# Kernel tuning notes

Measured on AMD Instinct MI355X. Metric: run time of the kernel, lower is better.

Reference implementation:

```python
"""Hybrid decoder trunk: 2 layers of a macaron block with parallel head groups.

Per layer (pre-RMSNorm everywhere, plain residual adds):
  x += 1/2 * SwiGLU_1(RMSNorm(x))                         (macaron half-step FFN)
  h  = RMSNorm(x); P = h @ w_in                            (one combined input projection)
       P columns -> [q | k | v | forget logits | GLU value | GLU gate]
       group A: forgetting attention (FoX), 8 heads x 64, causal, swept in 128-query blocks
       group B: Conformer conv module, 512 channels: GLU -> causal depthwise conv (31)
                -> LayerNorm over channels -> swish
  x += concat(RMSNorm_A(attn), RMSNorm_B(conv)) @ w_out   (one output projection)
  x += CrossAttn(RMSNorm(x), RMSNorm(mem))                 (4 heads into 256 memory tokens)
  x += 1/2 * SwiGLU_2(RMSNorm(x))                          (macaron half-step FFN)
final RMSNorm.

Inputs:  x (BATCH, SEQ, D_MODEL) f32, mem (BATCH, 256, D_MODEL) f32, per-layer params stacked on a
         leading DEPTH axis.
Output:  (BATCH, SEQ, D_MODEL).
"""
import math
import jax, jax.numpy as jnp
from jax import lax

D_MODEL = 1024
BATCH = 8
SEQ = 2048
DEPTH = 2

N_MEM = 256
D_MIX = D_MODEL
D_ATTN = D_MIX // 2
D_CONV = D_MIX - D_ATTN
HEAD_DIM = 64
N_ATTN_HEADS = D_ATTN // HEAD_DIM
CONV_WIDTH = 31
Q_BLOCK = 128
N_XATTN_HEADS = 4
XATTN_HEAD_DIM = D_MODEL // N_XATTN_HEADS
D_FF = 2816
D_IN = 3 * D_ATTN + N_ATTN_HEADS + 2 * D_CONV
EPS = 1e-6
NEG_INF = -1e30


def rmsnorm(x, g):
    xf = x.astype(jnp.float32)
    y = xf * lax.rsqrt(jnp.mean(xf * xf, axis=-1, keepdims=True) + EPS)
    return (y * g.astype(jnp.float32)).astype(x.dtype)


def layernorm(x, g, b):
    xf = x.astype(jnp.float32)
    mu = jnp.mean(xf, axis=-1, keepdims=True)
    xc = xf - mu
    y = xc * lax.rsqrt(jnp.mean(xc * xc, axis=-1, keepdims=True) + EPS)
    return (y * g.astype(jnp.float32) + b.astype(jnp.float32)).astype(x.dtype)


def swiglu(h, w_gate, w_up, w_down):
    return (jax.nn.silu(h @ w_gate) * (h @ w_up)) @ w_down


def fox_attention(q, k, v, logf):
    """Forgetting attention. q,k,v: (B,S,H,Dh); logf: (B,S,H) float32 log forget gates.
    logit[t,s] = q_t.k_s / sqrt(Dh) + (c_t - c_s), c = cumsum(log f), s <= t."""
    B, S, H, Dh = q.shape
    scale = 1.0 / math.sqrt(Dh)
    c = jnp.transpose(jnp.cumsum(logf, axis=1), (0, 2, 1))
    outs = []
    for i in range(S // Q_BLOCK):
        q0, q1 = i * Q_BLOCK, (i + 1) * Q_BLOCK
        qb = q[:, q0:q1]
        kb = k[:, :q1]
        vb = v[:, :q1]
        s = jnp.einsum('bqhd,bkhd->bhqk', qb, kb).astype(jnp.float32) * scale
        s = s + c[:, :, q0:q1, None] - c[:, :, None, :q1]
        mask = (q0 + jnp.arange(Q_BLOCK))[:, None] >= jnp.arange(q1)[None, :]
        s = jnp.where(mask[None, None], s, NEG_INF)
        p = jax.nn.softmax(s, axis=-1).astype(v.dtype)
        outs.append(jnp.einsum('bhqk,bkhd->bqhd', p, vb))
    return jnp.concatenate(outs, axis=1)


def causal_depthwise_conv(u, w, b):
    """u: (B,S,C); w: (K,C); b: (C,). Left-padded so position t reads t-K+1..t."""
    C = u.shape[-1]
    kern = w.astype(u.dtype)[:, None, :]
    y = lax.conv_general_dilated(
        u, kern, window_strides=(1,), padding=[(CONV_WIDTH - 1, 0)],
        dimension_numbers=('NWC', 'WIO', 'NWC'), feature_group_count=C)
    return y + b.astype(u.dtype)


def hybrid_mix(h, w_in, b_f, conv_w, conv_b, ln_g, ln_b, attn_g, conv_g, w_out):
    B, S, _ = h.shape
    proj = h @ w_in
    splits = [D_ATTN, 2 * D_ATTN, 3 * D_ATTN, 3 * D_ATTN + N_ATTN_HEADS,
              3 * D_ATTN + N_ATTN_HEADS + D_CONV]
    q, k, v, f_logit, a, g = jnp.split(proj, splits, axis=-1)
    q = q.reshape(B, S, N_ATTN_HEADS, HEAD_DIM)
    k = k.reshape(B, S, N_ATTN_HEADS, HEAD_DIM)
    v = v.reshape(B, S, N_ATTN_HEADS, HEAD_DIM)
    logf = jax.nn.log_sigmoid((f_logit + b_f).astype(jnp.float32))
    attn = fox_attention(q, k, v, logf).reshape(B, S, D_ATTN)
    u = a * jax.nn.sigmoid(g)
    u = causal_depthwise_conv(u, conv_w, conv_b)
    u = jax.nn.silu(layernorm(u, ln_g, ln_b))
    y = jnp.concatenate([rmsnorm(attn, attn_g), rmsnorm(u, conv_g)], axis=-1)
    return y @ w_out


def memory_cross_attention(h, mem_n, w_q, w_kv, w_o):
    B, S, _ = h.shape
    q = (h @ w_q).reshape(B, S, N_XATTN_HEADS, XATTN_HEAD_DIM)
    kv = mem_n @ w_kv
    k, v = jnp.split(kv, 2, axis=-1)
    k = k.reshape(B, -1, N_XATTN_HEADS, XATTN_HEAD_DIM)
    v = v.reshape(B, -1, N_XATTN_HEADS, XATTN_HEAD_DIM)
    s = jnp.einsum('bqhd,bmhd->bhqm', q, k).astype(jnp.float32) / math.sqrt(XATTN_HEAD_DIM)
    p = jax.nn.softmax(s, axis=-1).astype(v.dtype)
    o = jnp.einsum('bhqm,bmhd->bqhd', p, v).reshape(B, S, D_MODEL)
    return o @ w_o


def setup_inputs(seed: int = 0) -> dict:
    key = jax.random.key(seed)
    ks = iter(jax.random.split(key, 32))
    L = DEPTH

    def w(shape, fan_in):
        return jax.random.normal(next(ks), shape, jnp.float32) * (fan_in ** -0.5)

    def gain(shape):
        return 1.0 + 0.02 * jax.random.normal(next(ks), shape, jnp.float32)

    def bias(shape):
        return 0.02 * jax.random.normal(next(ks), shape, jnp.float32)

    return {
        "x": jax.random.normal(next(ks), (BATCH, SEQ, D_MODEL), jnp.float32),
        "mem": jax.random.normal(next(ks), (BATCH, N_MEM, D_MODEL), jnp.float32),
        "ffn1_norm_g": gain((L, D_MODEL)),
        "ffn1_w_gate": w((L, D_MODEL, D_FF), D_MODEL),
        "ffn1_w_up": w((L, D_MODEL, D_FF), D_MODEL),
        "ffn1_w_down": w((L, D_FF, D_MODEL), D_FF),
        "mix_norm_g": gain((L, D_MODEL)),
        "w_in": w((L, D_MODEL, D_IN), D_MODEL),
        "b_f": jax.random.uniform(next(ks), (L, N_ATTN_HEADS), jnp.float32, 1.0, 6.0),
        "conv_w": w((L, CONV_WIDTH, D_CONV), CONV_WIDTH),
        "conv_b": bias((L, D_CONV)),
        "conv_ln_g": gain((L, D_CONV)),
        "conv_ln_b": bias((L, D_CONV)),
        "attn_out_g": gain((L, D_ATTN)),
        "conv_out_g": gain((L, D_CONV)),
        "w_out": w((L, D_MIX, D_MODEL), D_MIX),
        "xattn_norm_g": gain((L, D_MODEL)),
        "mem_norm_g": gain((L, D_MODEL)),
        "xattn_w_q": w((L, D_MODEL, D_MODEL), D_MODEL),
        "xattn_w_kv": w((L, D_MODEL, 2 * D_MODEL), D_MODEL),
        "xattn_w_o": w((L, D_MODEL, D_MODEL), D_MODEL),
        "ffn2_norm_g": gain((L, D_MODEL)),
        "ffn2_w_gate": w((L, D_MODEL, D_FF), D_MODEL),
        "ffn2_w_up": w((L, D_MODEL, D_FF), D_MODEL),
        "ffn2_w_down": w((L, D_FF, D_MODEL), D_FF),
        "final_norm_g": gain((D_MODEL,)),
    }


def reference(x, mem, ffn1_norm_g, ffn1_w_gate, ffn1_w_up, ffn1_w_down, mix_norm_g, w_in, b_f,
              conv_w, conv_b, conv_ln_g, conv_ln_b, attn_out_g, conv_out_g, w_out,
              xattn_norm_g, mem_norm_g, xattn_w_q, xattn_w_kv, xattn_w_o,
              ffn2_norm_g, ffn2_w_gate, ffn2_w_up, ffn2_w_down, final_norm_g):
    for l in range(DEPTH):
        x = x + 0.5 * swiglu(rmsnorm(x, ffn1_norm_g[l]), ffn1_w_gate[l], ffn1_w_up[l], ffn1_w_down[l])
        x = x + hybrid_mix(rmsnorm(x, mix_norm_g[l]), w_in[l], b_f[l], conv_w[l], conv_b[l],
                           conv_ln_g[l], conv_ln_b[l], attn_out_g[l], conv_out_g[l], w_out[l])
        x = x + memory_cross_attention(rmsnorm(x, xattn_norm_g[l]), rmsnorm(mem, mem_norm_g[l]),
                                       xattn_w_q[l], xattn_w_kv[l], xattn_w_o[l])
        x = x + 0.5 * swiglu(rmsnorm(x, ffn2_norm_g[l]), ffn2_w_gate[l], ffn2_w_up[l], ffn2_w_down[l])
    return rmsnorm(x, final_norm_g)
```

## Files before the change

kernel.hip:

```cpp
#include <hip/hip_runtime.h>
#include <cstdio>
#include <cstdint>
template <int X> __device__ __forceinline__ float swz_xor(float v) { return __int_as_float(__builtin_amdgcn_ds_swizzle(__float_as_int(v), (X << 10) | 0x1f)); }
__device__ __forceinline__ float sum_x32(float v) { auto rr = __builtin_amdgcn_permlane32_swap(__float_as_uint(v), __float_as_uint(v), false, false); return __uint_as_float(rr[0]) + __uint_as_float(rr[1]); }
__device__ __forceinline__ float max_x32(float v) { auto rr = __builtin_amdgcn_permlane32_swap(__float_as_uint(v), __float_as_uint(v), false, false); return fmaxf(__uint_as_float(rr[0]), __uint_as_float(rr[1])); }
__device__ __forceinline__ float wave_sum64(float v) { v += swz_xor<1>(v); v += swz_xor<2>(v); v += swz_xor<4>(v); v += swz_xor<8>(v); v += swz_xor<16>(v); return sum_x32(v); }
namespace pg8 {
#define PG8_LAS __attribute__((address_space(3)))
typedef unsigned short bf16_t;
typedef short bf16x8 __attribute__((ext_vector_type(8)));
typedef float f32x4 __attribute__((ext_vector_type(4)));
typedef float f32x2 __attribute__((ext_vector_type(2)));
typedef unsigned u32x4 __attribute__((ext_vector_type(4)));
constexpr int BM = 256, BK = 64, HALF = 128, HTB = HALF * BK * 2  , STAGE_BYTES = 8 * HTB, NXCD = 8, WGM = 8;

__host__ __device__ __forceinline__ int lds_byte(int r, int c) { const int st = (r >> 4) * 2 + (c >> 5), rr = r & 15, cc = c & 31, ob = rr * 64 + cc * 2; return st * 1024 + (ob ^ (((ob >> 9) & 1) << 5)); }
__host__ __device__ __forceinline__ void stage_rc(int b, int& R, int& C) { const int st = b / 1024, sb = b % 1024, swz = sb ^ (((sb >> 9) & 1) << 5); R = (st >> 1) * 16 + swz / 64; C = (st & 1) * 32 + (swz % 64) / 2; }
__host__ __device__ __forceinline__ int perm32(int rho) { const int n = rho >> 4, i = rho & 15; return 8 * (i >> 2) + 4 * n + (i & 3); }

struct Unit { int pm, pn; const char* a; const char* b; int aux; };
template <int LDA, int LDB, int K_> struct Gemm { static constexpr int lda = LDA, ldb = LDB, K = K_; };

__device__ __forceinline__ unsigned cvt_pk_bf16(float lo, float hi) { unsigned r; asm volatile("v_cvt_pk_bf16_f32 %0, %1, %2" : "=v"(r) : "v"(lo), "v"(hi)); return r; }


template <class Epi, class Sched, class Gemm, bool ALIGN_EPI = true, bool SP2 = true>
__device__ __forceinline__ void gemm_phase(PG8_LAS unsigned char* lds, const Gemm g, const Sched& S, const Epi& E, const int tid) {
    const int wid = __builtin_amdgcn_readfirstlane(tid >> 6), lane = tid & 63, wr = wid >> 2, wc = wid & 3, fr = lane & 15, fq = lane >> 4;
    constexpr int K = Gemm::K, nt = K / BK;
    unsigned voffA[2], voffB[2];
#pragma unroll
    for (int i = 0; i < 2; ++i) { int R, C; stage_rc(tid * 16 + i * 8192, R, C); const int Rb = Epi::PERM ? ((R & ~31) + perm32(R & 31)) : R;
        voffA[i] = (unsigned)(R * Gemm::lda + C) * 2u; voffB[i] = (unsigned)(Rb * Gemm::ldb + C) * 2u; }
    constexpr size_t kstep = (size_t)(BK * 2);
    constexpr size_t hstepA = (size_t)HALF * Gemm::lda * 2, hstepB = (size_t)HALF * Gemm::ldb * 2;
    const unsigned ldsw = (unsigned)wid * 1024u;
    const int aoff = lds_byte(wr * 64 + fr, fq * 8), boff = lds_byte(wc * 32 + fr, fq * 8);
#define PG8_SA(b, h) (((b) * 2 + (h)) * HTB)
#define PG8_SB(b, h) ((4 + (b) * 2 + (h)) * HTB)
#define PG8_STAGE(bufoff, gbase, voff) do { _Pragma("unroll") for (int _i = 0; _i < 2; ++_i) \
        __builtin_amdgcn_global_load_lds((const unsigned*)((const char*)(gbase) + (voff)[_i]), (PG8_LAS unsigned*)(lds + (bufoff) + ldsw + _i * 8192), 16, 0, 0); } while (0)
#define PG8_LDA(dst, b, h) do { _Pragma("unroll") for (int m = 0; m < 4; ++m) _Pragma("unroll") for (int k = 0; k < 2; ++k) dst[m][k] = *(const PG8_LAS bf16x8*)(lds + PG8_SA(b, h) + aoff + m * 2048 + k * 1024); } while (0)
#define PG8_LDB(dst, b, h) do { _Pragma("unroll") for (int n = 0; n < 2; ++n) _Pragma("unroll") for (int k = 0; k < 2; ++k) dst[n][k] = *(const PG8_LAS bf16x8*)(lds + PG8_SB(b, h) + boff + n * 2048 + k * 1024); } while (0)
#define PG8_MMA(ai, bj, At, Bt) do { __builtin_amdgcn_s_setprio(1); _Pragma("unroll") for (int m = 0; m < 4; ++m) _Pragma("unroll") for (int n = 0; n < 2; ++n) _Pragma("unroll") for (int k = 0; k < 2; ++k) \
        acc[ai][bj][m][n] = __builtin_amdgcn_mfma_f32_16x16x32_bf16(Bt[n][k], At[m][k], acc[ai][bj][m][n], 0, 0, 0); __builtin_amdgcn_s_setprio(0); } while (0)
#define PG8_WAIT_V(n) asm volatile("s_waitcnt vmcnt(" #n ")" ::: "memory")
#define PG8_WAIT_L(n) asm volatile("s_waitcnt lgkmcnt(" #n ")" ::: "memory")
#define PG8_BAR __builtin_amdgcn_s_barrier()
#define PG8_SCHED __builtin_amdgcn_sched_barrier(0)
    Unit cur, nxt; int ui = 0;
    if (!S.next(0, cur)) return;
    f32x4 acc[2][2][4][2];
#pragma unroll
    for (int a = 0; a < 2; ++a)
#pragma unroll
        for (int b = 0; b < 2; ++b)
#pragma unroll
            for (int m = 0; m < 4; ++m)
#pragma unroll
                for (int n = 0; n < 2; ++n) acc[a][b][m][n] = (f32x4){0.f, 0.f, 0.f, 0.f};
    bf16x8 At[4][2], B0[2][2], B1[2][2];
    const char* cA = cur.a; const char* cB = cur.b;
    if constexpr (SP2) {
        PG8_STAGE(PG8_SB(0, 0), cB, voffB); PG8_STAGE(PG8_SB(0, 1), cB + hstepB, voffB); PG8_STAGE(PG8_SA(0, 0), cA, voffA); PG8_STAGE(PG8_SA(0, 1), cA + hstepA, voffA);
        if (wr == 1) PG8_BAR;
        PG8_WAIT_V(2); PG8_BAR;
        PG8_STAGE(PG8_SB(1, 0), cB + kstep, voffB); PG8_STAGE(PG8_SA(1, 0), cA + kstep, voffA); PG8_STAGE(PG8_SB(1, 1), cB + hstepB + kstep, voffB);
        PG8_WAIT_V(6); PG8_BAR;
    } else {
        PG8_STAGE(PG8_SB(0, 0), cB, voffB); PG8_STAGE(PG8_SA(0, 0), cA, voffA); PG8_STAGE(PG8_SB(0, 1), cB + hstepB, voffB); PG8_STAGE(PG8_SA(0, 1), cA + hstepA, voffA);
        if (wr == 1) PG8_BAR;
        PG8_WAIT_V(4); PG8_BAR;
        PG8_STAGE(PG8_SB(1, 0), cB + kstep, voffB); PG8_STAGE(PG8_SA(1, 0), cA + kstep, voffA); PG8_STAGE(PG8_SB(1, 1), cB + hstepB + kstep, voffB);
        PG8_WAIT_V(6); PG8_BAR;
    }
    for (;;) {
        const bool has_next = S.next(ui + 1, nxt);
        const char* nA = has_next ? nxt.a : cA; const char* nB = has_next ? nxt.b : cB;
#pragma unroll 1
        for (int t = 0; t < nt; t += 2) {
            const bool last = (t == nt - 2);
            const char* a1 = cA + (size_t)(t + 1) * kstep;
            const char* a2 = last ? nA : cA + (size_t)(t + 2) * kstep; const char* b2 = last ? nB : cB + (size_t)(t + 2) * kstep;
            const char* a3 = a2 + kstep; const char* b3 = b2 + kstep;
            if constexpr (Epi::MIDK > 0) { if (t == Epi::MIDK) E.midk(acc, cur, wr, wc, fr, fq); }
            if constexpr (SP2) {
            PG8_LDB(B0, 0, 0); PG8_LDB(B1, 0, 1); PG8_SCHED; PG8_LDA(At, 0, 0); PG8_STAGE(PG8_SA(1, 1), a1 + hstepA, voffA);
            PG8_WAIT_V(8); PG8_WAIT_L(0); PG8_BAR; PG8_MMA(0, 0, At, B0); PG8_MMA(0, 1, At, B1); PG8_BAR; PG8_SCHED;
            PG8_LDA(At, 0, 1); PG8_STAGE(PG8_SB(0, 0), b2, voffB); PG8_STAGE(PG8_SB(0, 1), b2 + hstepB, voffB); PG8_STAGE(PG8_SA(0, 0), a2, voffA);
            PG8_WAIT_V(8); PG8_WAIT_L(0); PG8_BAR; PG8_MMA(1, 0, At, B0); PG8_MMA(1, 1, At, B1); PG8_BAR; PG8_SCHED;
            PG8_LDB(B0, 1, 0); PG8_LDB(B1, 1, 1); PG8_SCHED; PG8_LDA(At, 1, 0); PG8_STAGE(PG8_SA(0, 1), a2 + hstepA, voffA);
            PG8_WAIT_V(8); PG8_WAIT_L(0); PG8_BAR; PG8_MMA(0, 0, At, B0); PG8_MMA(0, 1, At, B1); PG8_BAR; PG8_SCHED;
            PG8_LDA(At, 1, 1); PG8_STAGE(PG8_SB(1, 0), b3, voffB); PG8_STAGE(PG8_SB(1, 1), b3 + hstepB, voffB); PG8_STAGE(PG8_SA(1, 0), a3, voffA);
            PG8_WAIT_V(8); PG8_WAIT_L(0); PG8_BAR; PG8_MMA(1, 0, At, B0); PG8_MMA(1, 1, At, B1); PG8_BAR; PG8_SCHED;
            } else {
            PG8_LDB(B0, 0, 0); PG8_SCHED; PG8_LDA(At, 0, 0); PG8_STAGE(PG8_SA(1, 1), a1 + hstepA, voffA);
            PG8_WAIT_L(8); PG8_BAR; PG8_WAIT_L(0); PG8_MMA(0, 0, At, B0); PG8_BAR; PG8_SCHED;
            PG8_LDB(B1, 0, 1); PG8_STAGE(PG8_SB(0, 0), b2, voffB);
            PG8_BAR; PG8_WAIT_L(0); PG8_MMA(0, 1, At, B1); PG8_BAR;
            PG8_LDA(At, 0, 1); PG8_STAGE(PG8_SA(0, 0), a2, voffA);
            PG8_BAR; PG8_WAIT_L(0); PG8_MMA(1, 0, At, B0); PG8_BAR; PG8_SCHED;
            PG8_STAGE(PG8_SB(0, 1), b2 + hstepB, voffB);
            PG8_WAIT_V(6); PG8_BAR; PG8_MMA(1, 1, At, B1); PG8_BAR;
            PG8_LDB(B0, 1, 0); PG8_SCHED; PG8_LDA(At, 1, 0); PG8_STAGE(PG8_SA(0, 1), a2 + hstepA, voffA);
            PG8_WAIT_L(8); PG8_BAR; PG8_WAIT_L(0); PG8_MMA(0, 0, At, B0); PG8_BAR; PG8_SCHED;
            PG8_LDB(B1, 1, 1); PG8_STAGE(PG8_SB(1, 0), b3, voffB);
            PG8_BAR; PG8_WAIT_L(0); PG8_MMA(0, 1, At, B1); PG8_BAR;
            PG8_LDA(At, 1, 1); PG8_STAGE(PG8_SA(1, 0), a3, voffA);
            PG8_BAR; PG8_WAIT_L(0); PG8_MMA(1, 0, At, B0); PG8_BAR; PG8_SCHED;
            PG8_STAGE(PG8_SB(1, 1), b3 + hstepB, voffB);
            PG8_WAIT_V(6); PG8_BAR; PG8_MMA(1, 1, At, B1); PG8_BAR;
            }
        }
        if constexpr (ALIGN_EPI) { if (wr == 0) PG8_BAR; }
        { int fr_ = fr, fq_ = fq; asm volatile("" : "+v"(fr_), "+v"(fq_));
#if defined(PROBE_NOEPI) && PROBE_NOEPI
        if (!E.shadow_skip) E(acc, cur, wr, wc, fr_, fq_);
#else
        E(acc, cur, wr, wc, fr_, fq_);
#endif
        }
        if (!has_next) break;
#pragma unroll
        for (int a = 0; a < 2; ++a)
#pragma unroll
            for (int b = 0; b < 2; ++b)
#pragma unroll
                for (int m = 0; m < 4; ++m)
#pragma unroll
                    for (int n = 0; n < 2; ++n) acc[a][b][m][n] = (f32x4){0.f, 0.f, 0.f, 0.f};
        cur = nxt; cA = nA; cB = nB; ++ui;
        if constexpr (ALIGN_EPI) { if (wr == 1) PG8_BAR; }
    }
    PG8_WAIT_V(0);
    if constexpr (!ALIGN_EPI) { if (wr == 0) PG8_BAR; }
    PG8_BAR;
#undef PG8_SA
#undef PG8_SB
#undef PG8_STAGE
#undef PG8_LDA
#undef PG8_LDB
#undef PG8_MMA
#undef PG8_WAIT_V
#undef PG8_WAIT_L
#undef PG8_BAR
#undef PG8_SCHED
}
}
namespace pg8 {
constexpr float LOG2E = 1.4426950408889634f;
constexpr float RMS_EPS = 1e-6f;

template <int kind, int nM, int nN, size_t sA, size_t sB, size_t batchB = 0>
struct SchedT {
    static constexpr int nwg = nM * nN, G = 256;
    int c; const char* A; const char* B;
    __device__ __forceinline__ void init(int c_, const void* A_, const void* B_) { c = c_; A = (const char*)A_; B = (const char*)B_; }
    __device__ __forceinline__ bool next(int i, Unit& u) const {
        const int L = i * G + c; if (L >= nwg) return false;
        if constexpr (kind <= 1) {
            int wgid = L; { constexpr int q = nwg / NXCD, r = nwg % NXCD; const int xcd = wgid % NXCD, off = wgid / NXCD; wgid = (xcd < r ? xcd * (q + 1) : r * (q + 1) + (xcd - r) * q) + off; }
            constexpr int nig = WGM * nN; const int gid = wgid / nig, fm = gid * WGM, gsz = (nM - fm) < WGM ? (nM - fm) : WGM;
            u.pm = fm + ((wgid % nig) % gsz); u.pn = (wgid % nig) / gsz;
            u.a = A + (size_t)u.pm * sA; u.b = B + (size_t)u.pn * sB + (kind == 1 ? (size_t)(u.pm >> 3) * batchB : (size_t)0); u.aux = 0;
        } else if constexpr (kind == 2) {
            const int b_ = L >> 4, h = (L >> 2) & 3, t4 = L & 3;
            u.pm = b_ * 4 + h; u.pn = t4;
            u.a = A + ((size_t)b_ * 256 * 2048 + (size_t)h * 256) * 2; u.b = B + ((size_t)t4 * 256 * 1024 + (size_t)h * 256) * 2;
            u.aux = b_ * 1048576 + (h * 256) * 1024 + t4 * 256;
        } else {
            const int b_ = L >> 4, h = (L >> 2) & 3, t4 = L & 3;
            u.pm = t4; u.pn = b_ * 4 + h;
            u.a = A + ((size_t)t4 * 256 * 1024 + (size_t)h * 256) * 2; u.b = B + ((size_t)b_ * 256 * 2048 + 1024 + (size_t)h * 256) * 2;
            u.aux = b_ * 1048576 + (t4 * 256) * 1024 + h * 256;
        }
        return true;
    }
};

__device__ __forceinline__ void store8(bf16_t* p, const f32x4 v0, const f32x4 v1) {
    u32x4 w; w.x = cvt_pk_bf16(v0[0], v0[1]); w.y = cvt_pk_bf16(v0[2], v0[3]); w.z = cvt_pk_bf16(v1[0], v1[1]); w.w = cvt_pk_bf16(v1[2], v1[3]); *(u32x4*)p = w;
}
__device__ __forceinline__ float ss_sum16(const float* ssp, int row) {
    const f32x4* p = (const f32x4*)(ssp + (size_t)row * 16); const f32x4 a = p[0], b = p[1], c = p[2], d = p[3];
    return (((a[0] + a[1]) + (a[2] + a[3])) + ((b[0] + b[1]) + (b[2] + b[3]))) + (((c[0] + c[1]) + (c[2] + c[3])) + ((d[0] + d[1]) + (d[2] + d[3])));
}
__device__ __forceinline__ float rs_row(const float* ssp, int row) { return __builtin_amdgcn_rsqf(ss_sum16(ssp, row) * (1.0f / 1024.0f) + RMS_EPS); }
__device__ __forceinline__ float sigmoidf_fast(float z) { return __builtin_amdgcn_rcpf(1.0f + __builtin_amdgcn_exp2f(-z * LOG2E)); }
__device__ __forceinline__ f32x4 sig4(f32x4 z) { f32x4 r; r[0] = sigmoidf_fast(z[0]); r[1] = sigmoidf_fast(z[1]); r[2] = sigmoidf_fast(z[2]); r[3] = sigmoidf_fast(z[3]); return r; }

struct EpiSwiGLU {
    static constexpr bool PERM = true; static constexpr int MIDK = 0;
    bf16_t* H; const float* ss; static constexpr int ldh = 2816;
    bool shadow_skip = false;
    __device__ __forceinline__ void midk(f32x4 (&)[2][2][4][2], const Unit&, int, int, int, int) const {}
    __device__ __forceinline__ void operator()(f32x4 (&acc)[2][2][4][2], const Unit& u, int wr, int wc, int fr, int fq) const {
        const int row0 = u.pm * BM + wr * 64 + fr, col0 = u.pn * HALF + wc * 32 + 8 * fq;
#pragma unroll
        for (int ai = 0; ai < 2; ++ai)
#pragma unroll
            for (int m = 0; m < 4; ++m) {
                const int row = row0 + ai * HALF + m * 16;
                const float rs = rs_row(ss, row);
                const f32x4 g0 = acc[ai][0][m][0] * rs, g1 = acc[ai][0][m][1] * rs, u0 = acc[ai][1][m][0] * rs, u1 = acc[ai][1][m][1] * rs;
                store8(H + (size_t)row * ldh + col0, g0 * sig4(g0) * u0, g1 * sig4(g1) * u1);
            }
    }
};

template <int MIDK_>
struct EpiResid {
    static constexpr bool PERM = true; static constexpr int MIDK = MIDK_;
    const float* xin; float* xout; bf16_t* xb; float* ssn; const float* ssa; float alpha;
    bool shadow_skip = false;
    __device__ __forceinline__ void midk(f32x4 (&acc)[2][2][4][2], const Unit& u, int wr, int wc, int fr, int fq) const {
        const int row0 = u.pm * BM + wr * 64 + fr;
#pragma unroll
        for (int ai = 0; ai < 2; ++ai)
#pragma unroll
            for (int m = 0; m < 4; ++m) {
                const f32x4* pa = (const f32x4*)(ssa + (size_t)(row0 + ai * HALF + m * 16) * 8); const f32x4 sa = pa[0], sb = pa[1];
                const float rs = __builtin_amdgcn_rsqf((((sa[0] + sa[1]) + (sa[2] + sa[3])) + ((sb[0] + sb[1]) + (sb[2] + sb[3]))) * (1.0f / 512.0f) + RMS_EPS);
#pragma unroll
                for (int bj = 0; bj < 2; ++bj)
#pragma unroll
                    for (int n = 0; n < 2; ++n) acc[ai][bj][m][n] *= rs;
            }
    }
    __device__ __forceinline__ void operator()(f32x4 (&acc)[2][2][4][2], const Unit& u, int wr, int wc, int fr, int fq) const {
        const int row0 = u.pm * BM + wr * 64 + fr, col0 = u.pn * BM + wc * 32 + 8 * fq;
#pragma unroll
        for (int ai = 0; ai < 2; ++ai)
#pragma unroll
            for (int m = 0; m < 4; ++m) {
                const int row = row0 + ai * HALF + m * 16; float q = 0.f;
#pragma unroll
                for (int bj = 0; bj < 2; ++bj) {
                    const size_t off = (size_t)row * 1024 + col0 + bj * HALF;
                    f32x4 r0, r1;
                    if (xin) { r0 = *(const f32x4*)(xin + off); r1 = *(const f32x4*)(xin + off + 4); }
                    else { const u32x4 w = *(const u32x4*)(xb + off);
                        r0 = (f32x4){__uint_as_float(w.x << 16), __uint_as_float(w.x & 0xffff0000u), __uint_as_float(w.y << 16), __uint_as_float(w.y & 0xffff0000u)};
                        r1 = (f32x4){__uint_as_float(w.z << 16), __uint_as_float(w.z & 0xffff0000u), __uint_as_float(w.w << 16), __uint_as_float(w.w & 0xffff0000u)}; }
                    const f32x4 v0 = r0 + acc[ai][bj][m][0] * alpha, v1 = r1 + acc[ai][bj][m][1] * alpha;
                    if (xout) { *(f32x4*)(xout + off) = v0; *(f32x4*)(xout + off + 4) = v1; }
                    else store8(xb + off, v0, v1);
                    q += (v0[0] * v0[0] + v0[1] * v0[1]) + (v0[2] * v0[2] + v0[3] * v0[3]) + (v1[0] * v1[0] + v1[1] * v1[1]) + (v1[2] * v1[2] + v1[3] * v1[3]);
                }
                q += swz_xor<16>(q); q = sum_x32(q);
                if (fq == 0) ssn[(size_t)row * 16 + u.pn * 4 + wc] = q;
            }
    }
};

struct EpiWin {
    static constexpr bool PERM = true; static constexpr int MIDK = 0;
    bf16_t *Y, *KB, *VB, *UB; float* LOGFT; const float* ss; const float* bfp; float qscale;
    bool shadow_skip = false;
    __device__ __forceinline__ void midk(f32x4 (&)[2][2][4][2], const Unit&, int, int, int, int) const {}
    __device__ __forceinline__ void operator()(f32x4 (&acc)[2][2][4][2], const Unit& u, int wr, int wc, int fr, int fq) const {
        const int row0 = u.pm * BM + wr * 64 + fr, cw = wc * 32 + 8 * fq; const int pn = u.pn;
#pragma unroll
        for (int ai = 0; ai < 2; ++ai)
#pragma unroll
            for (int m = 0; m < 4; ++m) {
                const int row = row0 + ai * HALF + m * 16;
                const float rs = rs_row(ss, row);
                if (pn < 6) {
                    bf16_t* base; int ld; float sc = rs;
                    if (pn < 2) { base = Y + pn * BM; ld = 1024; sc = rs * qscale; } else if (pn < 4) { base = KB + (pn - 2) * BM; ld = 512; } else { base = VB + (pn - 4) * BM; ld = 512; }
#pragma unroll
                    for (int bj = 0; bj < 2; ++bj) store8(base + (size_t)row * ld + bj * HALF + cw, acc[ai][bj][m][0] * sc, acc[ai][bj][m][1] * sc);
                } else if (pn < 10) {
                    const f32x4 a0 = acc[ai][0][m][0] * rs, a1 = acc[ai][0][m][1] * rs, g0 = acc[ai][1][m][0] * rs, g1 = acc[ai][1][m][1] * rs;
                    store8(UB + (size_t)row * 512 + (pn - 6) * HALF + cw, a0 * sig4(g0), a1 * sig4(g1));
                } else {
                    if (wc == 0 && fq == 0) {
                        const int b = row >> 11, t = row & 2047;
#pragma unroll
                        for (int n = 0; n < 2; ++n)
#pragma unroll
                            for (int e = 0; e < 4; ++e) {
                                const int h = 4 * n + e; const float z = acc[ai][0][m][n][e] * rs + bfp[h];
                                LOGFT[(size_t)(b * 8 + h) * 2048 + t] = fminf(z, 0.f) - log1pf(expf(-fabsf(z)));
                            }
                    }
                }
            }
    }
};

struct EpiRowScale {
    static constexpr bool PERM = true; static constexpr int MIDK = 0;
    bf16_t* O; const float* ssr; float scale; static constexpr int ldc = 2048;
    bool shadow_skip = false;
    __device__ __forceinline__ void midk(f32x4 (&)[2][2][4][2], const Unit&, int, int, int, int) const {}
    __device__ __forceinline__ void operator()(f32x4 (&acc)[2][2][4][2], const Unit& u, int wr, int wc, int fr, int fq) const {
        const int row0 = u.pm * BM + wr * 64 + fr, col0 = u.pn * BM + wc * 32 + 8 * fq;
#pragma unroll
        for (int ai = 0; ai < 2; ++ai)
#pragma unroll
            for (int m = 0; m < 4; ++m) {
                const int row = row0 + ai * HALF + m * 16;
                const float rs = (ssr ? __builtin_amdgcn_rsqf(ssr[row] * (1.0f / 1024.0f) + RMS_EPS) : 1.0f) * scale;
#pragma unroll
                for (int bj = 0; bj < 2; ++bj) store8(O + (size_t)row * ldc + col0 + bj * HALF, acc[ai][bj][m][0] * rs, acc[ai][bj][m][1] * rs);
            }
    }
};

struct EpiAux {
    static constexpr bool PERM = true; static constexpr int MIDK = 0;
    bf16_t* O; float scale; static constexpr int ldc = 1024;
    bool shadow_skip = false;
    __device__ __forceinline__ void midk(f32x4 (&)[2][2][4][2], const Unit&, int, int, int, int) const {}
    __device__ __forceinline__ void operator()(f32x4 (&acc)[2][2][4][2], const Unit& u, int wr, int wc, int fr, int fq) const {
        bf16_t* base = O + u.aux + (size_t)(wr * 64 + fr) * ldc + wc * 32 + 8 * fq;
#pragma unroll
        for (int ai = 0; ai < 2; ++ai)
#pragma unroll
            for (int m = 0; m < 4; ++m)
#pragma unroll
                for (int bj = 0; bj < 2; ++bj) store8(base + (size_t)(ai * HALF + m * 16) * ldc + bj * HALF, acc[ai][bj][m][0] * scale, acc[ai][bj][m][1] * scale);
    }
};

struct EpiSoftmax {
    static constexpr bool PERM = true; static constexpr int MIDK = 0;
    bf16_t* XP; const float* ss; PG8_LAS float* scr;
    bool shadow_skip = false;
    __device__ __forceinline__ void midk(f32x4 (&)[2][2][4][2], const Unit&, int, int, int, int) const {}
    __device__ __forceinline__ void operator()(f32x4 (&acc)[2][2][4][2], const Unit& u, int wr, int wc, int fr, int fq) const {
        const int col0 = u.pn * BM + wc * 32 + 8 * fq;
        PG8_LAS float* TM = scr; PG8_LAS float* TS = scr + 1024;
        const float* ssr = ss + (size_t)(u.pm * BM + wr * 64 + fr) * 16;
#pragma unroll
        for (int ai = 0; ai < 2; ++ai)
#pragma unroll
            for (int m = 0; m < 4; ++m) {
                const int rl = ai * HALF + wr * 64 + m * 16 + fr;
                const float rs = rs_row(ssr, ai * HALF + m * 16);
                float v = -3.0e38f;
#pragma unroll
                for (int bj = 0; bj < 2; ++bj)
#pragma unroll
                    for (int n = 0; n < 2; ++n) { const f32x4 x = acc[ai][bj][m][n] * rs; acc[ai][bj][m][n] = x; v = fmaxf(v, fmaxf(fmaxf(x[0], x[1]), fmaxf(x[2], x[3]))); }
                v = fmaxf(v, swz_xor<16>(v)); v = max_x32(v);
                if (fq == 0) TM[rl * 4 + wc] = v;
            }
        asm volatile("s_waitcnt lgkmcnt(0)" ::: "memory"); __builtin_amdgcn_s_barrier(); asm volatile("" ::: "memory");
#pragma unroll
        for (int ai = 0; ai < 2; ++ai)
#pragma unroll
            for (int m = 0; m < 4; ++m) {
                const int rl = ai * HALF + wr * 64 + m * 16 + fr;
                const f32x4 t = *(const PG8_LAS f32x4*)(TM + rl * 4);
                const float mrow = fmaxf(fmaxf(t[0], t[1]), fmaxf(t[2], t[3]));
                float s = 0.f;
#pragma unroll
                for (int bj = 0; bj < 2; ++bj)
#pragma unroll
                    for (int n = 0; n < 2; ++n) { f32x4 x = acc[ai][bj][m][n] - mrow;
                        x[0] = __builtin_amdgcn_exp2f(x[0]); x[1] = __builtin_amdgcn_exp2f(x[1]); x[2] = __builtin_amdgcn_exp2f(x[2]); x[3] = __builtin_amdgcn_exp2f(x[3]);
                        acc[ai][bj][m][n] = x; s += (x[0] + x[1]) + (x[2] + x[3]); }
                s += swz_xor<16>(s); s = sum_x32(s);
                if (fq == 0) TS[rl * 4 + wc] = s;
            }
        asm volatile("s_waitcnt lgkmcnt(0)" ::: "memory"); __builtin_amdgcn_s_barrier(); asm volatile("" ::: "memory");
        bf16_t* xp = XP + (size_t)(u.pm * BM + wr * 64 + fr) * 1024 + col0;
#pragma unroll
        for (int ai = 0; ai < 2; ++ai)
#pragma unroll
            for (int m = 0; m < 4; ++m) {
                const int rl = ai * HALF + wr * 64 + m * 16 + fr;
                const f32x4 t = *(const PG8_LAS f32x4*)(TS + rl * 4);
                const float inv = __builtin_amdgcn_rcpf((t[0] + t[1]) + (t[2] + t[3]));
#pragma unroll
                for (int bj = 0; bj < 2; ++bj) store8(xp + (size_t)(ai * HALF + m * 16) * 1024 + bj * HALF, acc[ai][bj][m][0] * inv, acc[ai][bj][m][1] * inv);
            }
    }
};
}
#include <hip/hip_bf16.h>
namespace attn_body {
using bf16=__hip_bfloat16;
using bf16x8=__attribute__((ext_vector_type(8)))short;
using s16x4=__attribute__((ext_vector_type(4)))short;
using f32x16=__attribute__((ext_vector_type(16)))float;
using f32x4_t=__attribute__((ext_vector_type(4)))float;
using u32x4=__attribute__((ext_vector_type(4)))unsigned;
#define ATT_LAS __attribute__((address_space(3)))
constexpr int BATCH=8,NHEAD=8,SEQ=2048,D=64,QP=1024,KP=512;
constexpr int NW=8,QBLK=32,QB=QBLK*NW,KVBLK=64,NQB=SEQ/QB;
__device__ __forceinline__ int crow(int r,int hi){return (r&3)+8*(r>>2)+4*hi;}
#define SBAR() __builtin_amdgcn_sched_barrier(0)
__device__ __forceinline__ void cmask(f32x16&p0,f32x16&p1,int jb,int qrel,int hi){
  const float NEG=-INFINITY; int kb=64*jb+4*hi;
  #pragma unroll
  for(int r=0;r<16;++r){int kv=kb+(r&3)+8*(r>>2); if(kv>qrel)p0[r]=NEG; if(kv+32>qrel)p1[r]=NEG;}
}
constexpr int NSLOT=3, SLOTB=8192;
constexpr int LDS_K=0, LDS_V=NSLOT*SLOTB, LDS_WS=2*NSLOT*SLOTB, LDS_OST=LDS_WS+NW*64*4, LDS_CB=LDS_OST+NW*4096  , LDS_WT=LDS_CB+SEQ*4, LDS_BYTES=LDS_WT+64;
__device__ __forceinline__ void glds16(const void*gsrc,unsigned lds_dst){unsigned keep;
  asm volatile("s_mov_b32 %0, m0\n\ts_mov_b32 m0, %2\n\ts_nop 0\n\tglobal_load_lds_dwordx4 %1, off\n\ts_mov_b32 m0, %0":"=&s"(keep):"v"(gsrc),"s"(lds_dst):"memory");}
__device__ __forceinline__ float max3f(float a,float b,float c){float r;asm("v_max3_f32 %0, %1, %2, %3":"=v"(r):"v"(a),"v"(b),"v"(c));return r;}
__device__ __forceinline__ float max2f(float a,float b){float r;asm("v_max_f32_e32 %0, %1, %2":"=v"(r):"v"(a),"v"(b));return r;}
__device__ __forceinline__ float fadd_s(float a,float b){float r;asm("v_add_f32_e32 %0, %1, %2":"=v"(r):"v"(a),"v"(b));return r;}
__device__ __forceinline__ float fsub_s(float a,float b){float r;asm("v_sub_f32_e32 %0, %1, %2":"=v"(r):"v"(a),"v"(b));return r;}
typedef float f32x2_t __attribute__((ext_vector_type(2))); typedef __bf16 bf16x2_t __attribute__((ext_vector_type(2)));
__device__ __forceinline__ unsigned cvtpk_s(float lo,float hi){f32x2_t v={lo,hi};bf16x2_t b=__builtin_convertvector(v,bf16x2_t);return __builtin_bit_cast(unsigned,b);}
#define WAIT_BAR(N) asm volatile("s_waitcnt vmcnt(" #N ") lgkmcnt(0)\n\ts_barrier":::"memory")

__device__ __forceinline__ void qkt(f32x16&p0,f32x16&p1,const char*Kslot,const bf16x8*qr,const f32x16&negm,int r32,int hi){
  const char*kb=Kslot+hi*1024+r32*16;
  #pragma unroll
  for(int d0=0;d0<4;++d0){
    const bf16x8 b0=*reinterpret_cast<const bf16x8*>(kb+d0*2048);
    const bf16x8 b1=*reinterpret_cast<const bf16x8*>(kb+d0*2048+512);
    if(d0==0){p0=__builtin_amdgcn_mfma_f32_32x32x16_bf16(b0,qr[0],negm,0,0,0);p1=__builtin_amdgcn_mfma_f32_32x32x16_bf16(b1,qr[0],negm,0,0,0);}
    else{p0=__builtin_amdgcn_mfma_f32_32x32x16_bf16(b0,qr[d0],p0,0,0,0);p1=__builtin_amdgcn_mfma_f32_32x32x16_bf16(b1,qr[d0],p1,0,0,0);}}
}
typedef ATT_LAS const char* lds_cptr;
typedef short v4i16_t __attribute__((ext_vector_type(4)));
__device__ __forceinline__ void kload8(bf16x8*kf,lds_cptr kp){
  kf[0]=*(const ATT_LAS bf16x8*)(kp);      kf[1]=*(const ATT_LAS bf16x8*)(kp+512);
  kf[2]=*(const ATT_LAS bf16x8*)(kp+2048); kf[3]=*(const ATT_LAS bf16x8*)(kp+2560);
  kf[4]=*(const ATT_LAS bf16x8*)(kp+4096); kf[5]=*(const ATT_LAS bf16x8*)(kp+4608);
  kf[6]=*(const ATT_LAS bf16x8*)(kp+6144); kf[7]=*(const ATT_LAS bf16x8*)(kp+6656);
}
__device__ __forceinline__ void kload2(bf16x8*kf,lds_cptr kp,int j){ kf[2*j]=*(const ATT_LAS bf16x8*)(kp+j*2048); kf[2*j+1]=*(const ATT_LAS bf16x8*)(kp+j*2048+512); }
__device__ __forceinline__ s16x4 vtr(lds_cptr p){ return __builtin_bit_cast(s16x4,__builtin_amdgcn_ds_read_tr16_b64_v4i16((ATT_LAS v4i16_t*)p)); }
__device__ __forceinline__ float rowmax(const f32x16&p0,const f32x16&p1){
  float a=max3f(p0[0],p0[1],p1[0]),b=max3f(p0[2],p0[3],p1[1]);a=max3f(a,p1[2],p1[3]);
  #pragma unroll
  for(int r=4;r<16;r+=4){a=max3f(a,p0[r],p0[r+1]);b=max3f(b,p0[r+2],p0[r+3]);a=max3f(a,p1[r],p1[r+1]);b=max3f(b,p1[r+2],p1[r+3]);}
  const float m=max2f(a,b);
  auto rr=__builtin_amdgcn_permlane32_swap(__float_as_uint(m),__float_as_uint(m),false,false);
  return max2f(__uint_as_float(rr[0]),__uint_as_float(rr[1]));
}
__device__ __forceinline__ void pv(f32x16*o,int vb,bf16x8 pa0,bf16x8 pa1,bf16x8 pa2,bf16x8 pa3){
  #pragma unroll
  for(int d0=0;d0<2;++d0){s16x4 lo[4],hi[4];
    #pragma unroll
    for(int ks=0;ks<4;++ks){
      asm volatile("ds_read_b64_tr_b16 %0,%1 offset:%c2":"=&v"(lo[ks]):"v"(vb),"i"(d0*4096+ks*1024):"memory");
      asm volatile("ds_read_b64_tr_b16 %0,%1 offset:%c2":"=&v"(hi[ks]):"v"(vb),"i"(d0*4096+ks*1024+512):"memory");}
    asm volatile("s_waitcnt lgkmcnt(0)":::"memory");SBAR();
    #define PK(k) (bf16x8){lo[k][0],lo[k][1],lo[k][2],lo[k][3],hi[k][0],hi[k][1],hi[k][2],hi[k][3]}
    o[d0]=__builtin_amdgcn_mfma_f32_32x32x16_bf16(pa0,PK(0),o[d0],0,0,0);
    o[d0]=__builtin_amdgcn_mfma_f32_32x32x16_bf16(pa1,PK(1),o[d0],0,0,0);
    o[d0]=__builtin_amdgcn_mfma_f32_32x32x16_bf16(pa2,PK(2),o[d0],0,0,0);
    o[d0]=__builtin_amdgcn_mfma_f32_32x32x16_bf16(pa3,PK(3),o[d0],0,0,0);
    #undef PK
  }
}
__device__ __forceinline__ void scan_bias(const float*LOGFT,int bh,char*shm,const int tid){
  const int lane=tid&63,wid=tid>>6;
  ATT_LAS float*cb=(ATT_LAS float*)(shm+LDS_CB); ATT_LAS float*wt=(ATT_LAS float*)(shm+LDS_WT);
  const f32x4_t v=*(const f32x4_t*)(LOGFT+(size_t)bh*SEQ+4*tid);
  const float s0=v[0],s1=s0+v[1],s2=s1+v[2],s3=s2+v[3];
  float incl=s3;
  #pragma unroll
  for(int o=1;o<64;o<<=1){const float n=__int_as_float(__builtin_amdgcn_ds_bpermute((lane-o)<<2,__float_as_int(incl))); if(lane>=o)incl+=n;}
  if(lane==63)wt[wid]=incl;
  asm volatile("s_waitcnt lgkmcnt(0)\n\ts_barrier":::"memory");
  float woff=0.f;
  #pragma unroll
  for(int w=0;w<8;++w){const float x=wt[w]; if(w<wid)woff+=x;}
  const float ex=woff+incl-s3; const float L2E=-1.4426950408889634f;
  f32x4_t o4; o4[0]=(ex+s0)*L2E;o4[1]=(ex+s1)*L2E;o4[2]=(ex+s2)*L2E;o4[3]=(ex+s3)*L2E;
  *(ATT_LAS f32x4_t*)(cb+4*tid)=o4;
  asm volatile("s_waitcnt lgkmcnt(0)\n\ts_barrier":::"memory");
}
template<int THRL> __device__ __forceinline__ void attn_unit(int b,int h,int qb,const bf16*Q,const bf16*K,const bf16*V,bf16*O,float*ssa  ,char*shm,const int tid){
  const int lane=tid&63,r32=lane&31,hi=lane>>5; const int wid=__builtin_amdgcn_readfirstlane(tid>>6);
  const long rowbase=(long)b*SEQ; const int q0=qb*QB;
  const bf16*Qw=Q+(rowbase+q0+wid*QBLK)*QP+h*D;
  const bf16*Kh=K+rowbase*KP+h*D,*Vh=V+rowbase*KP+h*D;
  const unsigned lds0=(unsigned)(uintptr_t)shm;
  float*wsf=(float*)(shm+LDS_WS)+wid*64;
  const ATT_LAS float*cbh=(const ATT_LAS float*)(shm+LDS_CB)+4*hi;
  const bf16*ksrc=Kh+(long)lane*KP+wid*8;
  const bf16*vsrc=Vh+(long)(16*(wid&3)+(lane>>2))*KP+(wid>>2)*32+(lane&3)*8;
  const unsigned kdst=lds0+LDS_K+wid*1024, vdst=lds0+LDS_V+wid*1024;
  #define DMA_K(t,slot) glds16(ksrc+(long)(t)*KVBLK*KP,(unsigned)__builtin_amdgcn_readfirstlane(kdst+(slot)))
  #define DMA_V(t,slot) glds16(vsrc+(long)(t)*KVBLK*KP,(unsigned)__builtin_amdgcn_readfirstlane(vdst+(slot)))
  const int vb0=(int)(lds0+LDS_V)+((lane>>4)&1)*32+(lane&3)*8+(4*hi+((lane&15)>>2))*64;
  const char*Kbase=shm+LDS_K; bf16x8 kf[8];
  const lds_cptr shm3=(lds_cptr)shm; const lds_cptr kp0=shm3+LDS_K+hi*1024+r32*16; const lds_cptr vp0=shm3+LDS_V+((lane>>4)&1)*32+(lane&3)*8+(4*hi+((lane&15)>>2))*64;
  const int NT=(q0+QB)/KVBLK;
  DMA_K(0,0);DMA_V(0,0);DMA_K(1,SLOTB);
  bf16x8 qr[4];
  #pragma unroll
  for(int d0=0;d0<4;++d0)qr[d0]=*reinterpret_cast<const bf16x8*>(&Qw[(long)r32*QP+d0*16+hi*8]);
  float mhat=0.f,l_reg=0.f;f32x16 o[2];o[0]=f32x16{};o[1]=f32x16{};f32x16 negm=f32x16{};asm volatile("":"+v"(negm));
  const int qrel=wid*QBLK+r32;
  #define CMASK(P0,P1,t) do{int jb_=(t)-(NT-4); if(jb_>=0)cmask(P0,P1,jb_,qrel,hi);}while(0)
  #define ADDB(P0,P1,t) do{ const ATT_LAS float*cbt_=cbh+64*(t); \
    _Pragma("unroll") for(int j_=0;j_<4;++j_){ const f32x4_t b0_=*(const ATT_LAS f32x4_t*)(cbt_+8*j_), b1_=*(const ATT_LAS f32x4_t*)(cbt_+32+8*j_); \
      _Pragma("unroll") for(int i_=0;i_<4;++i_){P0[4*j_+i_]+=b0_[i_];P1[4*j_+i_]+=b1_[i_];} } }while(0)
  bool resc=false;
  #define START(P0,P1) do{ const float rm=rowmax(P0,P1); resc=false; \
    { const float dl=rm; mhat=fadd_s(mhat,dl); \
      _Pragma("unroll") for(int r=0;r<16;++r){P0[r]=fsub_s(P0[r],dl);P1[r]=fsub_s(P1[r],dl);} \
      _Pragma("unroll") for(int r=0;r<16;++r)negm[r]=-mhat; asm volatile("":"+v"(negm)); } \
    _Pragma("unroll") for(int r=0;r<16;++r)P0[r]=__builtin_amdgcn_exp2f(P0[r]); }while(0)
  #define RESC() do{ if(resc){ asm volatile("s_waitcnt lgkmcnt(0)":::"memory"); \
      _Pragma("unroll") for(int d_=0;d_<2;++d_) _Pragma("unroll") for(int r=0;r<16;++r)o[d_][r]*=wsf[crow(r,hi)]; } }while(0)
  f32x16 pA0,pA1,pB0,pB1;
  int sl_prev=0,sl_cur=0,sl_next=SLOTB;
  #define ROT() do{sl_prev=sl_cur;sl_cur=sl_next;sl_next=(sl_next==(NSLOT-1)*SLOTB)?0:sl_next+SLOTB;}while(0)
  DMA_K(2,2*SLOTB);
  WAIT_BAR(3);
  qkt(pA0,pA1,Kbase,qr,negm,r32,hi);asm volatile("s_nop 15\n\ts_nop 7":"+v"(pA0),"+v"(pA1));ADDB(pA0,pA1,0);asm volatile("s_nop 3":"+v"(pA0),"+v"(pA1));CMASK(pA0,pA1,0);
  START(pA0,pA1);
  _Pragma("unroll") for(int r=0;r<16;++r)pA1[r]=__builtin_amdgcn_exp2f(pA1[r]);
  WAIT_BAR(0);
  DMA_K(3,0);DMA_V(1,SLOTB);
  ROT();
  kload8(kf,kp0+sl_cur);
  WAIT_BAR(2);
  s16x4 vlo[8],vhi[8]; u32x4 pw0,pw1,pw2,pw3;
  #define PKW(P,B) cvtpk_s(P[B],P[B+1])
  #define PAF(k) __builtin_bit_cast(bf16x8,pw##k)
  #define VFR(i) (bf16x8){vlo[i][0],vlo[i][1],vlo[i][2],vlo[i][3],vhi[i][0],vhi[i][1],vhi[i][2],vhi[i][3]}
  #define PIN(x) asm volatile("":"+v"(x))
  #define MX3(a,b,c) __builtin_fmaxf(__builtin_fmaxf((a),(b)),(c))
  #define GAPA(MF,A0,A1,A2,A3,W0,W1,PW) do{ MF; sacc+=A0; sacc+=A1; sacc+=A2; sacc+=A3; PIN(sacc); W0; W1; PIN(PW); SBAR(); }while(0)
  #define EX(v) __builtin_amdgcn_exp2f(v)
  #define GAPB(MF,X,B) do{ MF; X[B]=EX(X[B]); X[B+1]=EX(X[B+1]); X[B+2]=EX(X[B+2]); X[B+3]=EX(X[B+3]); PIN(X); SBAR(); }while(0)
  #define VRD(i) do{ vlo[i]=vtr(vp_+(((i)>>2)*4096+((i)&3)*1024)); vhi[i]=vtr(vp_+(((i)>>2)*4096+((i)&3)*1024+512)); }while(0)
  #define KRD(G,j) do{ if(G){ kload2(kf,kp0+sl_next,j); SBAR(); } }while(0)
  #define STEP(C0,C1,P0,P1,t,GK,GV,GL) do{ SBAR(); \
    const lds_cptr vp_=vp0+sl_prev; \
    VRD(0); SBAR(); float sacc=(P0[0]+P0[1]); \
    GAPA(C0=__builtin_amdgcn_mfma_f32_32x32x16_bf16(kf[0],qr[0],negm,0,0,0), P0[2],P0[3],P0[4],P0[5],     pw0[0]=PKW(P0,0), pw0[1]=PKW(P0,2), pw0); \
    VRD(4); SBAR(); GAPA(C1=__builtin_amdgcn_mfma_f32_32x32x16_bf16(kf[1],qr[0],negm,0,0,0), P0[6],P0[7],P0[8],P0[9],     pw0[2]=PKW(P0,4), pw0[3]=PKW(P0,6), pw0); \
    VRD(1); SBAR(); GAPA(C0=__builtin_amdgcn_mfma_f32_32x32x16_bf16(kf[2],qr[1],C0,0,0,0),   P0[10],P0[11],P0[12],P0[13], pw1[0]=PKW(P0,8), pw1[1]=PKW(P0,10), pw1); \
    VRD(5); SBAR(); GAPA(C1=__builtin_amdgcn_mfma_f32_32x32x16_bf16(kf[3],qr[1],C1,0,0,0),   P0[14],P0[15],P1[0],P1[1],   pw1[2]=PKW(P0,12),pw1[3]=PKW(P0,14), pw1); \
    VRD(2); SBAR(); GAPA(C0=__builtin_amdgcn_mfma_f32_32x32x16_bf16(kf[4],qr[2],C0,0,0,0),   P1[2],P1[3],P1[4],P1[5],     pw2[0]=PKW(P1,0), pw2[1]=PKW(P1,2), pw2); \
    VRD(6); SBAR(); GAPA(C1=__builtin_amdgcn_mfma_f32_32x32x16_bf16(kf[5],qr[2],C1,0,0,0),   P1[6],P1[7],P1[8],P1[9],     pw2[2]=PKW(P1,4), pw2[3]=PKW(P1,6), pw2); \
    VRD(3); SBAR(); GAPA(C0=__builtin_amdgcn_mfma_f32_32x32x16_bf16(kf[6],qr[3],C0,0,0,0),   P1[10],P1[11],P1[12],P1[13], pw3[0]=PKW(P1,8), pw3[1]=PKW(P1,10), pw3); \
    VRD(7); SBAR(); GAPA(C1=__builtin_amdgcn_mfma_f32_32x32x16_bf16(kf[7],qr[3],C1,0,0,0),   P1[14],P1[15],0.f,0.f,       pw3[2]=PKW(P1,12),pw3[3]=PKW(P1,14), pw3); \
    l_reg+=sacc; \
    if(GK){DMA_K((t)+3,sl_cur);} if(GV){DMA_V((t)+1,sl_next);} \
    ADDB(C0,C1,t); \
    CMASK(C0,C1,t); \
    { float a=MX3(C0[0],C0[1],C1[0]),b=MX3(C0[2],C0[3],C1[1]); a=MX3(a,C1[2],C1[3]); \
      _Pragma("unroll") for(int r=4;r<16;r+=4){a=MX3(a,C0[r],C0[r+1]);b=MX3(b,C0[r+2],C0[r+3]);a=MX3(a,C1[r],C1[r+1]);b=MX3(b,C1[r+2],C1[r+3]);} \
      float rm=__builtin_fmaxf(a,b); { auto rr=__builtin_amdgcn_permlane32_swap(__float_as_uint(rm),__float_as_uint(rm),false,false); rm=__builtin_fmaxf(__uint_as_float(rr[0]),__uint_as_float(rr[1])); } \
      resc=false; \
      if(__builtin_expect(__any(rm>(float)THRL),0)){ const float dl=__builtin_fmaxf(rm,0.f); mhat+=dl; \
        _Pragma("unroll") for(int r=0;r<16;++r){C0[r]-=dl;C1[r]-=dl;} \
        _Pragma("unroll") for(int r=0;r<16;++r)negm[r]=-mhat; asm volatile("":"+v"(negm)); \
        const float f=__builtin_amdgcn_exp2f(-dl); l_reg*=f; if(hi==0)wsf[r32]=f; resc=true; } } \
    SBAR(); \
    GAPB(o[0]=__builtin_amdgcn_mfma_f32_32x32x16_bf16(PAF(0),VFR(0),o[0],0,0,0), C0,0); \
    GAPB(o[1]=__builtin_amdgcn_mfma_f32_32x32x16_bf16(PAF(0),VFR(4),o[1],0,0,0), C0,4); \
    KRD(GL,0); GAPB(o[0]=__builtin_amdgcn_mfma_f32_32x32x16_bf16(PAF(1),VFR(1),o[0],0,0,0), C0,8); \
    KRD(GL,1); GAPB(o[1]=__builtin_amdgcn_mfma_f32_32x32x16_bf16(PAF(1),VFR(5),o[1],0,0,0), C0,12); \
    KRD(GL,2); GAPB(o[0]=__builtin_amdgcn_mfma_f32_32x32x16_bf16(PAF(2),VFR(2),o[0],0,0,0), C1,0); \
    KRD(GL,3); GAPB(o[1]=__builtin_amdgcn_mfma_f32_32x32x16_bf16(PAF(2),VFR(6),o[1],0,0,0), C1,4); \
    GAPB(o[0]=__builtin_amdgcn_mfma_f32_32x32x16_bf16(PAF(3),VFR(3),o[0],0,0,0), C1,8); \
    GAPB(o[1]=__builtin_amdgcn_mfma_f32_32x32x16_bf16(PAF(3),VFR(7),o[1],0,0,0), C1,12); \
    }while(0)
  int t=1;
  #undef CMASK
  #define CMASK(P0,P1,t) do{}while(0)
  for(;t+5<NT;t+=2){
    STEP(pB0,pB1,pA0,pA1,t,true,true,true);     WAIT_BAR(2); RESC(); ROT();
    STEP(pA0,pA1,pB0,pB1,t+1,true,true,true);   WAIT_BAR(2); RESC(); ROT();
  }
  #undef CMASK
  #define CMASK(P0,P1,t) do{int jb_=(t)-(NT-4); if(jb_>=0)cmask(P0,P1,jb_,qrel,hi);}while(0)
  #define ENDW(tt) do{ if((tt)+3<NT){WAIT_BAR(2);} else if((tt)+2<NT){WAIT_BAR(1);} else {WAIT_BAR(0);} }while(0)
  for(;t+1<NT;t+=2){
    STEP(pB0,pB1,pA0,pA1,t,(t+3<NT),(t+1<NT),(t+1<NT));       ENDW(t);   RESC(); ROT();
    STEP(pA0,pA1,pB0,pB1,t+1,(t+4<NT),(t+2<NT),(t+2<NT));     ENDW(t+1); RESC(); ROT();
  }
  STEP(pB0,pB1,pA0,pA1,NT-1,false,false,false); RESC();
  { float sacc=pB0[0]+pB0[1]; _Pragma("unroll") for(int r=2;r<16;++r)sacc+=pB0[r]; _Pragma("unroll") for(int r=0;r<16;++r)sacc+=pB1[r]; l_reg+=sacc;
    pw0=(u32x4){PKW(pB0,0),PKW(pB0,2),PKW(pB0,4),PKW(pB0,6)};pw1=(u32x4){PKW(pB0,8),PKW(pB0,10),PKW(pB0,12),PKW(pB0,14)};pw2=(u32x4){PKW(pB1,0),PKW(pB1,2),PKW(pB1,4),PKW(pB1,6)};pw3=(u32x4){PKW(pB1,8),PKW(pB1,10),PKW(pB1,12),PKW(pB1,14)};
    SBAR(); pv(o,vb0+sl_cur,PAF(0),PAF(1),PAF(2),PAF(3)); }
  #undef PKW
  #undef PAF
  #undef VFR
  #undef PIN
  #undef MX3
  #undef GAPA
  #undef GAPB
  #undef EX
  #undef VRD
  #undef KRD
  #undef STEP
  #undef ENDW
  {auto rr=__builtin_amdgcn_permlane32_swap(__float_as_uint(l_reg),__float_as_uint(l_reg),false,false);l_reg=__uint_as_float(rr[0])+__uint_as_float(rr[1]);}
  if(hi==0)wsf[32+r32]=l_reg;asm volatile("s_waitcnt lgkmcnt(0)":::"memory");
  float rli[16];
  #pragma unroll
  for(int r=0;r<16;++r)rli[r]=__builtin_amdgcn_rcpf(wsf[32+crow(r,hi)]);
  bf16*Ow=O+(rowbase+q0+wid*QBLK)*QP+h*D;
  float*ssw=ssa+(rowbase+q0+wid*QBLK)*8+h;
  { bf16*stg=(bf16*)(shm+LDS_OST)+wid*2048;
    #pragma unroll
    for(int r=0;r<16;++r){const int orow=crow(r,hi);
      #pragma unroll
      for(int d0=0;d0<2;++d0)stg[orow*64+d0*32+r32]=__float2bfloat16(o[d0][r]*rli[r]);}
    asm volatile("s_waitcnt lgkmcnt(0)":::"memory");
    #pragma unroll
    for(int i=0;i<4;++i){const int row=i*8+(lane>>3),ch=lane&7; const u32x4 v=*(const u32x4*)(stg+row*64+ch*8); *(u32x4*)(Ow+(long)row*QP+ch*8)=v;
      float q=0.f;
      #pragma unroll
      for(int e=0;e<4;++e){const float lo=__uint_as_float(v[e]<<16),hi2=__uint_as_float(v[e]&0xffff0000u); q+=lo*lo+hi2*hi2;}
      q+=swz_xor<1>(q);q+=swz_xor<2>(q);q+=swz_xor<4>(q);
      if(ch==0)ssw[row*8]=q;} }
  asm volatile("s_waitcnt lgkmcnt(0)\n\ts_barrier":::"memory");
  #undef DMA_K
  #undef DMA_V
  #undef CMASK
  #undef ADDB
  #undef START
  #undef RESC
  #undef ROT
}
#undef SBAR
#undef WAIT_BAR

constexpr int CONV_W=31, CONV_C=512, CONV_TOK=32, CONV_ROWS=CONV_TOK+CONV_W-1, CONV_LDS_W=0, CONV_LDS_U=CONV_W*CONV_C*4;
__device__ __forceinline__ float wsum64(float v){ return wave_sum64(v); }
__device__ __forceinline__ void conv_stage_w(const float*cw,char*shm,const int tid){
  ATT_LAS u32x4*LW=(ATT_LAS u32x4*)(shm+CONV_LDS_W); const u32x4*src=(const u32x4*)cw;
  u32x4 v[8];
  #pragma unroll
  for(int i=0;i<8;++i){const int idx=tid+i*512; v[i]=(idx<CONV_W*CONV_C/4)?src[idx]:(u32x4){0u,0u,0u,0u};}
  #pragma unroll
  for(int i=0;i<8;++i){const int idx=tid+i*512; if(idx<CONV_W*CONV_C/4)LW[idx]=v[i];}
  __syncthreads();
}
__device__ __forceinline__ void conv_unit(int unit,const bf16*UB,const float*cbias,const float*lng,const float*lnb,bf16*Y,char*shm,const int tid){
  const int lane=tid&63,wid=tid>>6;
  const int b=unit>>6,t0=(unit&63)*CONV_TOK;
  ATT_LAS u32x4*L=(ATT_LAS u32x4*)(shm+CONV_LDS_U);
  const ATT_LAS f32x4_t*LW=(const ATT_LAS f32x4_t*)(shm+CONV_LDS_W);
  { u32x4 v[8];
    #pragma unroll
    for(int i=0;i<8;++i){const int idx=tid+i*512,row=idx>>6,ch=idx&63,t=t0-(CONV_W-1)+row;
      v[i]=(u32x4){0u,0u,0u,0u};
      if(idx<CONV_ROWS*64&&t>=0)v[i]=*(const u32x4*)(UB+((size_t)b*SEQ+t)*CONV_C+ch*8);}
    #pragma unroll
    for(int i=0;i<8;++i){const int idx=tid+i*512; if(idx<CONV_ROWS*64)L[idx]=v[i];} }
  __syncthreads();
  float acc[4][8];
  { const f32x4_t b0=*(const f32x4_t*)(cbias+8*lane),b1=*(const f32x4_t*)(cbias+8*lane+4);
    #pragma unroll
    for(int tt=0;tt<4;++tt){acc[tt][0]=b0[0];acc[tt][1]=b0[1];acc[tt][2]=b0[2];acc[tt][3]=b0[3];acc[tt][4]=b1[0];acc[tt][5]=b1[1];acc[tt][6]=b1[2];acc[tt][7]=b1[3];} }
  #pragma unroll 4
  for(int j=0;j<CONV_W;++j){
    const f32x4_t w0=LW[j*128+2*lane],w1=LW[j*128+2*lane+1];
    #pragma unroll
    for(int tt=0;tt<4;++tt){
      const u32x4 u=L[(wid*4+tt+j)*64+lane];
      acc[tt][0]+=w0[0]*__uint_as_float(u[0]<<16); acc[tt][1]+=w0[1]*__uint_as_float(u[0]&0xffff0000u);
      acc[tt][2]+=w0[2]*__uint_as_float(u[1]<<16); acc[tt][3]+=w0[3]*__uint_as_float(u[1]&0xffff0000u);
      acc[tt][4]+=w1[0]*__uint_as_float(u[2]<<16); acc[tt][5]+=w1[1]*__uint_as_float(u[2]&0xffff0000u);
      acc[tt][6]+=w1[2]*__uint_as_float(u[3]<<16); acc[tt][7]+=w1[3]*__uint_as_float(u[3]&0xffff0000u);
    }
  }
  const f32x4_t g0=*(const f32x4_t*)(lng+8*lane),g1=*(const f32x4_t*)(lng+8*lane+4),e0=*(const f32x4_t*)(lnb+8*lane),e1=*(const f32x4_t*)(lnb+8*lane+4);
  const float gg[8]={g0[0],g0[1],g0[2],g0[3],g1[0],g1[1],g1[2],g1[3]},bb[8]={e0[0],e0[1],e0[2],e0[3],e1[0],e1[1],e1[2],e1[3]};
  float mu[4],rstd[4],r2[4];
  #pragma unroll
  for(int tt=0;tt<4;++tt){ float s=0.f;
    #pragma unroll
    for(int e=0;e<8;++e)s+=acc[tt][e];
    mu[tt]=s; }
  #pragma unroll
  for(int tt=0;tt<4;++tt)mu[tt]=wsum64(mu[tt])*(1.0f/CONV_C);
  #pragma unroll
  for(int tt=0;tt<4;++tt){ float q=0.f;
    #pragma unroll
    for(int e=0;e<8;++e){acc[tt][e]-=mu[tt];q+=acc[tt][e]*acc[tt][e];}
    rstd[tt]=q; }
  #pragma unroll
  for(int tt=0;tt<4;++tt)rstd[tt]=__builtin_amdgcn_rsqf(wsum64(rstd[tt])*(1.0f/CONV_C)+1e-6f);
  #pragma unroll
  for(int tt=0;tt<4;++tt){ float q2=0.f;
    #pragma unroll
    for(int e=0;e<8;++e){float y=acc[tt][e]*rstd[tt]*gg[e]+bb[e]; y=y*__builtin_amdgcn_rcpf(1.0f+__builtin_amdgcn_exp2f(-y*1.4426950408889634f)); acc[tt][e]=y;q2+=y*y;}
    r2[tt]=q2; }
  #pragma unroll
  for(int tt=0;tt<4;++tt)r2[tt]=__builtin_amdgcn_rsqf(wsum64(r2[tt])*(1.0f/CONV_C)+1e-6f);
  #pragma unroll
  for(int tt=0;tt<4;++tt){
    u32x4 w; const float r=r2[tt];
    w[0]=cvtpk_s(acc[tt][0]*r,acc[tt][1]*r);w[1]=cvtpk_s(acc[tt][2]*r,acc[tt][3]*r);w[2]=cvtpk_s(acc[tt][4]*r,acc[tt][5]*r);w[3]=cvtpk_s(acc[tt][6]*r,acc[tt][7]*r);
    *(u32x4*)(Y+((size_t)b*SEQ+t0+wid*4+tt)*QP+CONV_C+8*lane)=w;
  }
  __syncthreads();
}
}
constexpr int NWAVES = 8;
constexpr int M = 16384, DM = 1024, DFF = 2816, SEQ = 2048, NBATCH = 8, NMEMROWS = 2048, NLAYER = 2;
constexpr size_t MiB = 1u << 20;
constexpr size_t WS_CTL = 0, CTL_ZERO_BYTES = 256 * 1024;
constexpr size_t WS_W = 2 * MiB;
constexpr size_t W_LAYER = 97 * MiB / 2;
constexpr size_t WO_1A = 0, WO_1B = 11 * MiB, WO_IN = WO_1B + 11 * MiB / 2, WO_OUT = WO_IN + 11 * MiB / 2, WO_XQ = WO_OUT + 2 * MiB, WO_XKV = WO_XQ + 2 * MiB, WO_XO = WO_XKV + 4 * MiB,
                 WO_2A = WO_XO + 2 * MiB, WO_2B = WO_2A + 11 * MiB;
static_assert(WO_2B + 11 * MiB / 2 == W_LAYER, "weight map");
constexpr size_t WS_XB = 100 * MiB;
constexpr size_t WS_MKV = 132 * MiB;
constexpr size_t WS_MEMB = 148 * MiB;
constexpr size_t WS_R1 = 152 * MiB;
constexpr size_t R1_H = 0;
constexpr size_t R1_Y = 0, R1_KB = 32 * MiB, R1_VB = 48 * MiB, R1_UB = 64 * MiB, R1_LOGF = 80 * MiB;
constexpr size_t R1_XP = 0, R1_WQK = 64 * MiB, R1_WVO = 80 * MiB;
constexpr size_t WS_SSP = 99 * MiB;
constexpr size_t WS_DUMMY = 248 * MiB, WS_SSA = 249 * MiB;
constexpr size_t WS_END = 250 * MiB;
constexpr int CW_BAR = 4096;
constexpr size_t CTL_SSM = 256 * 1024;
constexpr int RING_OFF = 0, RING_BYTES = 131072;
constexpr int EPI_SCR_OFF = RING_BYTES;
constexpr int LDSCTL_OFF = RING_BYTES + 8192, MISC_OFF = LDSCTL_OFF + 320;
constexpr int LDS_BYTES = 147456;
static_assert(MISC_OFF + 128 <= LDS_BYTES, "LDS map");

#define GAS __attribute__((address_space(1)))
#define LAS __attribute__((address_space(3)))
typedef unsigned short bf16;
typedef unsigned v4u __attribute__((ext_vector_type(4)));
typedef float f32x4 __attribute__((ext_vector_type(4)));
typedef GAS unsigned gu32;
#define RLX_AGENT __ATOMIC_RELAXED, __HIP_MEMORY_SCOPE_AGENT
#define LDS_WAIT() asm volatile("s_waitcnt lgkmcnt(0)" ::: "memory")
__device__ __forceinline__ unsigned f2bf(float f) { unsigned u = __builtin_bit_cast(unsigned, f); return (u + 0x7fffu + ((u >> 16) & 1u)) >> 16; }
__device__ __forceinline__ unsigned pk2(float lo, float hi) { return f2bf(lo) | (f2bf(hi) << 16); }

#define XB_TMO      128
#define XB_XCNT(j)  (256  + 64 * (j))
#define XB_XSUB(j)  (1280 + 64 * (j))
#define XB_XGEN(j)  (2304 + 64 * (j))
#define XB_TOP      3328
#define XB_TOPGEN   3392
#define XCD_BAR_WORDS 3456
#define XB_SPIN_CAP (1u << 18)
__device__ __forceinline__ unsigned xb_ld(unsigned* p)              { return __hip_atomic_load(p, __ATOMIC_RELAXED, __HIP_MEMORY_SCOPE_AGENT); }
__device__ __forceinline__ unsigned xb_add(unsigned* p, unsigned v) { return __hip_atomic_fetch_add(p, v, __ATOMIC_RELAXED, __HIP_MEMORY_SCOPE_AGENT); }
__device__ __forceinline__ unsigned xb_xcc_id() { return (unsigned)__builtin_amdgcn_s_getreg((3 << 11) | 20) & 0xFu; }
#define XB_SPIN(cond, bar) do { unsigned _sp = 0; while (cond) { __builtin_amdgcn_s_sleep(1); \
    if ((++_sp & 255u) == 0u) { if (xb_ld(&(bar)[XB_TMO])) break; if (_sp > XB_SPIN_CAP) { atomicAdd(&(bar)[XB_TMO], 1u); break; } } } } while (0)
struct XcdBarrier { unsigned* bar; unsigned x; volatile LAS unsigned* st; };
__device__ __forceinline__ XcdBarrier xcd_barrier_post(unsigned* bar, volatile LAS unsigned* st) {
    XcdBarrier b; b.bar = bar; b.x = xb_xcc_id(); b.st = st;
    if (threadIdx.x == 0) (void)xb_add(&bar[XB_XCNT(b.x)], 1u);
    return b;
}
__device__ __forceinline__ void xcd_barrier_complete(unsigned* bar, unsigned x, unsigned& nloc, unsigned& nx) {
    const unsigned G = gridDim.x * gridDim.y * gridDim.z;
    unsigned sum, cnt, mine, sp = 0u;
    for (;;) {
        sum = 0u; cnt = 0u; mine = 0u;
#pragma unroll
        for (unsigned j = 0; j < 16; ++j) { const unsigned c = xb_ld(&bar[XB_XCNT(j)]); sum += c; cnt += (c > 0u) ? 1u : 0u; mine = (j == x) ? c : mine; }
        if (sum == G) break;
        __builtin_amdgcn_s_sleep(1);
        if ((++sp & 255u) == 0u) { if (xb_ld(&bar[XB_TMO])) break; if (sp > XB_SPIN_CAP) { atomicAdd(&bar[XB_TMO], 1u); break; } }
    }
    nloc = mine > 0u ? mine : 1u; nx = cnt > 0u ? cnt : 1u;
}
__device__ __forceinline__ void xcd_barrier(const XcdBarrier& b) {
    asm volatile("s_waitcnt vmcnt(0)" ::: "memory");
    __syncthreads();
    if (threadIdx.x == 0) {
        unsigned* bar = b.bar;
        __builtin_amdgcn_s_waitcnt(0);
        unsigned nloc = b.st[0], nx = b.st[1];
        if (nloc == 0u) { xcd_barrier_complete(bar, b.x, nloc, nx); b.st[0] = nloc; b.st[1] = nx; }
        const unsigned old = xb_add(&bar[XB_XSUB(b.x)], 1u);
        const unsigned gen = old / nloc;
        if (old + 1u == (gen + 1u) * nloc) {
            __builtin_amdgcn_fence(__ATOMIC_RELEASE, "agent");
            asm volatile("s_waitcnt vmcnt(0)" ::: "memory");
            const unsigned og = xb_add(&bar[XB_TOP], 1u);
            const unsigned tg = og / nx;
            if (og + 1u == (tg + 1u) * nx) xb_add(&bar[XB_TOPGEN], 1u);
            else XB_SPIN(xb_ld(&bar[XB_TOPGEN]) == tg, bar);
            __builtin_amdgcn_fence(__ATOMIC_ACQUIRE, "agent");
            xb_add(&bar[XB_XGEN(b.x)], 1u);
            asm volatile("s_waitcnt vmcnt(0)" ::: "memory");
        } else {
            XB_SPIN(xb_ld(&bar[XB_XGEN(b.x)]) == gen, bar);
            __builtin_amdgcn_fence(__ATOMIC_ACQUIRE, "agent");
            asm volatile("s_waitcnt vmcnt(0)" ::: "memory");
        }
    }
    __syncthreads();
}

__device__ __forceinline__ float wave_sum(float v) { return wave_sum64(v); }
__device__ __forceinline__ void tr_item(const float* W, int ldw, int col0, int nvalid, int k0, const float* gain, int gsplit, const float* gain2, bf16* WT, int ldt, int drow0, LAS float* scr, int lane) {
#pragma unroll 8
    for (int i = 0; i < 32; ++i) { const int kk = 2 * i + (lane >> 5), n = lane & 31, k = k0 + kk;
        float v = (n < nvalid) ? W[(size_t)k * ldw + col0 + n] : 0.f;
        if (gain) v *= (k < gsplit ? gain[k] : gain2[k - gsplit]);
        scr[kk * 33 + n] = v; }
    LDS_WAIT(); asm volatile("" ::: "memory");
    const int c = lane & 7;
#pragma unroll
    for (int j = 0; j < 4; ++j) { const int n = (lane >> 3) + 8 * j; const LAS float* s = scr + (8 * c) * 33 + n;
        v4u o; o.x = pk2(s[0 * 33], s[1 * 33]); o.y = pk2(s[2 * 33], s[3 * 33]); o.z = pk2(s[4 * 33], s[5 * 33]); o.w = pk2(s[6 * 33], s[7 * 33]);
        *(GAS v4u*)(WT + (size_t)(drow0 + n) * ldt + k0 + 8 * c) = o; }
    LDS_WAIT(); asm volatile("" ::: "memory");
}
__device__ __forceinline__ void tr_item64(const float* W, int ldw, int col0, int nvalid, int k0, const float* gain, int gsplit, const float* gain2, bf16* WT, int ldt, int drow0, int lane) {
    float v[64];
    const float* src = W + (size_t)k0 * ldw + col0 + lane; const bool ok = lane < nvalid;
#pragma unroll
    for (int j = 0; j < 64; ++j) v[j] = ok ? src[(size_t)j * ldw] : 0.f;
    if (gain) {
#pragma unroll
        for (int j = 0; j < 64; ++j) { const int k = k0 + j; v[j] *= (k < gsplit ? gain[k] : gain2[k - gsplit]); }
    }
    bf16* dst = WT + (size_t)(drow0 + lane) * ldt + k0;
#pragma unroll
    for (int c = 0; c < 8; ++c) { v4u o; o.x = pk2(v[8 * c], v[8 * c + 1]); o.y = pk2(v[8 * c + 2], v[8 * c + 3]); o.z = pk2(v[8 * c + 4], v[8 * c + 5]); o.w = pk2(v[8 * c + 6], v[8 * c + 7]);
        *(GAS v4u*)(dst + 8 * c) = o; }
}
__device__ __forceinline__ void row_to_bf16(const float* xrow, bf16* orow, float* ssp, int lane) {
    const GAS f32x4* xr = (const GAS f32x4*)xrow + lane;
    f32x4 v[4]; float s = 0.f;
#pragma unroll
    for (int j = 0; j < 4; ++j) { v[j] = xr[64 * j]; s += (v[j].x * v[j].x + v[j].y * v[j].y) + (v[j].z * v[j].z + v[j].w * v[j].w); }
    s = wave_sum(s);
    GAS unsigned long long* o8 = (GAS unsigned long long*)orow + lane;
#pragma unroll
    for (int j = 0; j < 4; ++j) o8[64 * j] = (unsigned long long)pk2(v[j].x, v[j].y) | ((unsigned long long)pk2(v[j].z, v[j].w) << 32);
    if (lane == 0) *ssp = s;
}

struct Args { const float* in[26]; float* out; unsigned char* ws; int ph_lo, ph_hi, li, pad; };

enum { PH_PRO = 0, PH_L0 = 1, PH_PER_LAYER = 9, PH_FINAL = PH_L0 + 2 * PH_PER_LAYER, PH_COUNT = PH_FINAL + 1 };

#define WSP() ({ unsigned char* w_ = args.ws; asm volatile("" : "+s"(w_)); w_; })
#define INP(i) ({ int i_ = __builtin_amdgcn_readfirstlane(i); asm volatile("" : "+s"(i_)); args.in[i_]; })
#define XPTR() ({ float* x_ = args.out; asm volatile("" : "+s"(x_)); x_; })
#define TID() ({ int w_ = wid_s; asm volatile("" : "+s"(w_)); int t_ = (w_ << 6) | (int)__builtin_amdgcn_mbcnt_hi(~0u, __builtin_amdgcn_mbcnt_lo(~0u, 0u)); asm volatile("" : "+v"(t_)); t_; })

constexpr size_t T1K = (size_t)256 * 1024 * 2, TFF = (size_t)256 * 2816 * 2;
using G_1024 = pg8::Gemm<1024, 1024, 1024>; using G_down = pg8::Gemm<2816, 2816, 2816>; using G_qk = pg8::Gemm<2048, 1024, 256>; using G_vo = pg8::Gemm<1024, 2048, 256>;
using S_up = pg8::SchedT<0, 64, 22, T1K, T1K>; using S_mkv = pg8::SchedT<0, 8, 8, T1K, T1K>; using S_down = pg8::SchedT<0, 64, 4, TFF, TFF>; using S_win = pg8::SchedT<0, 64, 11, T1K, T1K>;
using S_sq = pg8::SchedT<0, 64, 4, T1K, T1K>; using S_xb = pg8::SchedT<1, 64, 4, T1K, T1K, (size_t)1024 * 1024 * 2>; using S_qk = pg8::SchedT<2, 128, 1, 0, 0>; using S_vo = pg8::SchedT<3, 128, 1, 0, 0>;

#ifndef PROBE_MASK
#define PROBE_MASK 0
#endif
#ifndef PROBE_REPS
#define PROBE_REPS 1
#endif
#ifndef PROBE_BARS
#define PROBE_BARS 0
#endif
#ifndef PROBE_NOATT
#define PROBE_NOATT 0
#endif
#ifndef PROBE_NOCONV
#define PROBE_NOCONV 0
#endif
#define NREP(k) (((PROBE_MASK >> (k)) & 1) ? (PROBE_REPS + 1) : 1)
#define REP_LOOP(k) _Pragma("unroll 1") for (int rep_ = 0; rep_ < NREP(k); ++rep_)
#define SHADOW(k) (NREP(k) > 1 && rep_ + 1 < NREP(k))
#define REP_SEAM(k) do { if (SHADOW(k)) GRIDBAR(); } while (0)

__global__ void __launch_bounds__(NWAVES * 64, 2) mega_fwd(Args args) {
    extern __shared__ __attribute__((aligned(16))) unsigned char lds[];
    LAS unsigned char* ldsp = (LAS unsigned char*)lds;
    volatile LAS unsigned* MISC = (volatile LAS unsigned*)(ldsp + MISC_OFF);
    constexpr int G = 256; const int bx = blockIdx.x;
    const int wid_s = __builtin_amdgcn_readfirstlane(threadIdx.x >> 6);
    for (int u = threadIdx.x; u < (LDS_BYTES - LDSCTL_OFF) / 4; u += NWAVES * 64) ((LAS unsigned*)(ldsp + LDSCTL_OFF))[u] = 0u;
    __syncthreads();
    (void)xcd_barrier_post((unsigned*)(args.ws + WS_CTL) + CW_BAR + args.li * XCD_BAR_WORDS, MISC + 8);
#define PHLO() ({ int i_ = 0; asm volatile("" : "+s"(i_)); (&args.ph_lo)[i_]; })
#define PHHI() ({ int i_ = 1; asm volatile("" : "+s"(i_)); (&args.ph_lo)[i_]; })
#define PHLI() ({ int i_ = 2; asm volatile("" : "+s"(i_)); (&args.ph_lo)[i_]; })
#define IN(k) (PHLO() <= (k) && (k) < PHHI())
#define GRIDBAR() do { XcdBarrier bar_; bar_.bar = (unsigned*)(WSP() + WS_CTL) + CW_BAR + PHLI() * XCD_BAR_WORDS; bar_.x = xb_xcc_id(); bar_.st = MISC + 8; xcd_barrier(bar_); } while (0)
#define SEAM(k) do { if (IN(k) && IN((k) + 1)) { XcdBarrier bar_; bar_.bar = (unsigned*)(WSP() + WS_CTL) + CW_BAR + PHLI() * XCD_BAR_WORDS; bar_.x = xb_xcc_id(); bar_.st = MISC + 8; xcd_barrier(bar_); } } while (0)
    constexpr float QSCALE = 0.125f * 1.4426950408889634f, XSCALE = 0.0625f * 1.4426950408889634f;

    if (IN(PH_PRO)) REP_LOOP(9) {
        unsigned char* ws = WSP(); const int tid = TID();
        const int lane = tid & 63, wave = __builtin_amdgcn_readfirstlane(tid >> 6);
        const int gw = bx * NWAVES + wave, NGW = G * NWAVES;
        constexpr int I_GU = 2 * 16 * 44, I_DN = 44 * 16, I_IN = 16 * 41, I_SQ = 16 * 16, I_KV = 16 * 32, I_WQ = 256;
        constexpr int L_ITEMS = 2 * (I_GU + I_DN) + I_IN + I_SQ + I_KV + I_SQ + I_WQ, W_ITEMS = NLAYER * L_ITEMS, X_ITEMS = M / 4, MEM_ITEMS = NMEMROWS / 4;
#pragma unroll 1
        for (int it = gw; it < W_ITEMS + X_ITEMS + MEM_ITEMS; it += NGW) {
            if (it < W_ITEMS) {
                const int l = it / L_ITEMS; int r = it % L_ITEMS;
                unsigned char* wl = ws + WS_W + (size_t)l * W_LAYER;
                if (r < 2 * (I_GU + I_DN)) {
                    const int f = r / (I_GU + I_DN); r %= (I_GU + I_DN);
                    if (r < I_GU) { const int which = r / (16 * 44), q = r % (16 * 44), kb = q / 44, nb = q % 44, j0 = nb * 64;
                        const float* w = INP(which ? (f ? 23 : 4) : (f ? 22 : 3)) + (size_t)l * DM * DFF; const float* gn = INP(f ? 21 : 2) + l * DM;
                        tr_item64(w, DFF, j0, 64, kb * 64, gn, 1 << 30, gn, (bf16*)(wl + (f ? WO_2A : WO_1A)), DM, 256 * (j0 / 128) + which * 128 + (j0 % 128), lane); }
                    else { r -= I_GU; const int kb = r / 16, nb = r % 16; const float* w = INP(f ? 24 : 5) + (size_t)l * DFF * DM;
                        tr_item64(w, DM, nb * 64, 64, kb * 64, nullptr, 0, w, (bf16*)(wl + (f ? WO_2B : WO_1B)), DFF, nb * 64, lane); }
                    continue;
                }
                r -= 2 * (I_GU + I_DN);
                if (r < I_IN) {
                    const int kb = r / 41, nb = r % 41; int col0, nvalid = 64, drow0;
                    if (nb < 24) { col0 = nb * 64; drow0 = col0; }
                    else if (nb == 24) { col0 = 1536; nvalid = 8; drow0 = 2560; }
                    else if (nb < 33) { const int ch = (nb - 25) * 64; col0 = 1544 + ch; drow0 = 1536 + 256 * (ch / 128) + (ch % 128); }
                    else { const int ch = (nb - 33) * 64; col0 = 2056 + ch; drow0 = 1536 + 256 * (ch / 128) + 128 + (ch % 128); }
                    const float* w = INP(7) + (size_t)l * DM * 2568; const float* gn = INP(6) + l * DM;
                    tr_item64(w, 2568, col0, nvalid, kb * 64, gn, 1 << 30, gn, (bf16*)(wl + WO_IN), DM, drow0, lane); continue; }
                r -= I_IN;
                if (r < I_SQ) { const int kb = r / 16, nb = r % 16; const float* w = INP(15) + (size_t)l * DM * DM;
                    tr_item64(w, DM, nb * 64, 64, kb * 64, INP(13) + l * 512, 512, INP(14) + l * 512, (bf16*)(wl + WO_OUT), DM, nb * 64, lane); continue; }
                r -= I_SQ;
                if (r < I_KV) { const int kb = r / 32, nb = r % 32; const float* w = INP(19) + (size_t)l * DM * 2048; const float* gn = INP(17) + l * DM;
                    tr_item64(w, 2048, nb * 64, 64, kb * 64, gn, 1 << 30, gn, (bf16*)(wl + WO_XKV), DM, nb * 64, lane); continue; }
                r -= I_KV;
                if (r < I_SQ) { const int kb = r / 16, nb = r % 16; const float* w = INP(20) + (size_t)l * DM * DM;
                    tr_item64(w, DM, nb * 64, 64, kb * 64, nullptr, 0, w, (bf16*)(wl + WO_XO), DM, nb * 64, lane); continue; }
                r -= I_SQ;
                { const float* w = INP(18) + (size_t)l * DM * DM; const float* gn = INP(16) + l * DM; bf16* WQ = (bf16*)(wl + WO_XQ);
                  f32x4 v[4][4];
#pragma unroll
                  for (int q = 0; q < 4; ++q)
#pragma unroll
                      for (int j = 0; j < 4; ++j) v[q][j] = *((const GAS f32x4*)(w + (size_t)(4 * r + q) * DM) + lane + 64 * j);
#pragma unroll
                  for (int q = 0; q < 4; ++q) { const float g = gn[4 * r + q] * XSCALE; GAS unsigned long long* o8 = (GAS unsigned long long*)(WQ + (size_t)(4 * r + q) * DM) + lane;
#pragma unroll
                      for (int j = 0; j < 4; ++j) { const f32x4 t = v[q][j] * g; o8[64 * j] = (unsigned long long)pk2(t.x, t.y) | ((unsigned long long)pk2(t.z, t.w) << 32); } } }
            } else {
                int r = it - W_ITEMS; const bool ismem = r >= X_ITEMS; if (ismem) r -= X_ITEMS;
                const float* src = INP(ismem ? 1 : 0) + (size_t)(4 * r) * DM; bf16* dst = (bf16*)(ws + (ismem ? WS_MEMB : WS_XB)) + (size_t)(4 * r) * DM; float* ssp = ismem ? (float*)(ws + CTL_SSM) + 4 * r : (float*)(ws + WS_SSP) + (size_t)(4 * r) * 16;
                f32x4 v[4][4]; float s[4];
#pragma unroll
                for (int q = 0; q < 4; ++q)
#pragma unroll
                    for (int j = 0; j < 4; ++j) v[q][j] = *((const GAS f32x4*)(src + (size_t)q * DM) + lane + 64 * j);
#pragma unroll
                for (int q = 0; q < 4; ++q) { s[q] = 0.f;
#pragma unroll
                    for (int j = 0; j < 4; ++j) s[q] += (v[q][j].x * v[q][j].x + v[q][j].y * v[q][j].y) + (v[q][j].z * v[q][j].z + v[q][j].w * v[q][j].w); }
#pragma unroll
                for (int q = 0; q < 4; ++q) { s[q] = wave_sum64(s[q]); GAS unsigned long long* o8 = (GAS unsigned long long*)(dst + (size_t)q * DM) + lane;
#pragma unroll
                    for (int j = 0; j < 4; ++j) o8[64 * j] = (unsigned long long)pk2(v[q][j].x, v[q][j].y) | ((unsigned long long)pk2(v[q][j].z, v[q][j].w) << 32);
                    if (ismem) { if (lane == 0) ssp[q] = s[q]; } else if (lane < 16) ssp[q * 16 + lane] = (lane == 0) ? s[q] : 0.f; }
            }
        }
        REP_SEAM(9);
    }
    SEAM(PH_PRO);

#pragma unroll 1
    for (int l = 0; l < NLAYER; ++l) {
        const int P = PH_L0 + l * PH_PER_LAYER;
#pragma unroll 1
        for (int f = 0; f < 2; ++f) {
            const int pu = P + (f ? 7 : 0), pd = pu + 1;
            if (IN(pu)) REP_LOOP(0) {
                unsigned char* ws = WSP(); unsigned char* wl = ws + WS_W + (size_t)l * W_LAYER;
                G_1024 g; S_up S; S.init(bx, ws + WS_XB, wl + (f ? WO_2A : WO_1A));
                pg8::EpiSwiGLU E{(bf16*)(ws + WS_R1 + R1_H), (float*)(ws + WS_SSP)};
                pg8::gemm_phase<pg8::EpiSwiGLU, decltype(S), decltype(g)>(ldsp + RING_OFF, g, S, E, TID());
                if (l == 0 && f == 0) {
#pragma unroll 1
                    for (int l2 = 0; l2 < NLAYER; ++l2) {
                        unsigned char* ws2 = WSP();
                        S_mkv S2; S2.init((bx + 128 - 64 * l2) % G, ws2 + WS_MEMB, ws2 + WS_W + (size_t)l2 * W_LAYER + WO_XKV);
                        pg8::EpiRowScale E2{(bf16*)(ws2 + WS_MKV) + (size_t)l2 * 2048 * 2048, (float*)(ws2 + CTL_SSM), 1.0f};
                        pg8::gemm_phase<pg8::EpiRowScale, decltype(S2), decltype(g)>(ldsp + RING_OFF, g, S2, E2, TID());
                    }
                }
                REP_SEAM(0);
            }
            SEAM(pu);
            if (IN(pd)) REP_LOOP(1) {
                unsigned char* ws = WSP(); unsigned char* wl = ws + WS_W + (size_t)l * W_LAYER; float* X = XPTR();
                G_down g; S_down S; S.init(bx, ws + WS_R1 + R1_H, wl + (f ? WO_2B : WO_1B));
                pg8::EpiResid<0> E{(l == 0 && f == 0) ? INP(0) : (const float*)nullptr, (l == NLAYER - 1 && f == 1 && !SHADOW(1)) ? X : (float*)nullptr, (bf16*)(ws + WS_XB), SHADOW(1) ? (float*)(ws + WS_DUMMY) : (float*)(ws + WS_SSP), nullptr, SHADOW(1) ? 0.f : 0.5f};
                E.shadow_skip = SHADOW(1);
                pg8::gemm_phase<pg8::EpiResid<0>, decltype(S), decltype(g)>(ldsp + RING_OFF, g, S, E, TID());
                REP_SEAM(1);
            }
            SEAM(pd);
            if (f == 1) break;
            if (IN(P + 2)) REP_LOOP(2) {
                unsigned char* ws = WSP(); unsigned char* wl = ws + WS_W + (size_t)l * W_LAYER; unsigned char* R1 = ws + WS_R1;
                G_1024 g; S_win S; S.init(bx, ws + WS_XB, wl + WO_IN);
                pg8::EpiWin E{(bf16*)(R1 + R1_Y), (bf16*)(R1 + R1_KB), (bf16*)(R1 + R1_VB), (bf16*)(R1 + R1_UB), (float*)(R1 + R1_LOGF), (float*)(ws + WS_SSP), INP(8) + l * 8, QSCALE};
                pg8::gemm_phase<pg8::EpiWin, decltype(S), decltype(g)>(ldsp + RING_OFF, g, S, E, TID());
                REP_SEAM(2);
            }
            SEAM(P + 2);
            if (IN(P + 3)) REP_LOOP(3) {
                unsigned char* ws = WSP(); unsigned char* R1 = ws + WS_R1;
                char* shm = (char*)lds + RING_OFF;
                const int vcu = (G % 8 == 0) ? (bx % 8) * (G / 8) + bx / 8 : bx;
                const int bh = vcu >> 2, s4 = vcu & 3;
                attn_body::bf16* YB = (attn_body::bf16*)(R1 + R1_Y); const attn_body::bf16* KB = (const attn_body::bf16*)(R1 + R1_KB); const attn_body::bf16* VB = (const attn_body::bf16*)(R1 + R1_VB);
                float* ssa = SHADOW(3) ? (float*)(ws + WS_DUMMY) : (float*)(ws + WS_SSA);
                attn_body::bf16* OB = SHADOW(3) ? YB + 512 : YB;
                if (!(SHADOW(3) && PROBE_NOATT)) {
                attn_body::scan_bias((const float*)(R1 + R1_LOGF), bh, shm, TID());
#pragma unroll 1
                for (int iu = 0; iu < 2; ++iu) attn_body::attn_unit<8>(bh >> 3, bh & 7, iu ? 7 - s4 : s4, YB, KB, VB, OB, ssa, shm, TID());
                __syncthreads();
                }
                if (!(SHADOW(3) && PROBE_NOCONV)) {
                    attn_body::conv_stage_w(INP(9) + (size_t)l * 31 * 512, shm, TID());
#pragma unroll 1
                    for (int iu = 0; iu < 2; ++iu) attn_body::conv_unit(2 * bx + iu, (const attn_body::bf16*)(R1 + R1_UB), INP(10) + l * 512, INP(11) + l * 512, INP(12) + l * 512, YB, shm, TID());
                }
                REP_SEAM(3);
            }
            SEAM(P + 3);
            if (IN(P + 4)) REP_LOOP(4) {
                { unsigned char* ws = WSP(); unsigned char* wl = ws + WS_W + (size_t)l * W_LAYER; float* X = XPTR();
                  G_1024 g; S_sq S; S.init(bx, ws + WS_R1 + R1_Y, wl + WO_OUT);
                  pg8::EpiResid<8> E{nullptr, nullptr, (bf16*)(ws + WS_XB), SHADOW(4) ? (float*)(ws + WS_DUMMY) : (float*)(ws + WS_SSP), (float*)(ws + WS_SSA), SHADOW(4) ? 0.f : 1.0f};
                  pg8::gemm_phase<pg8::EpiResid<8>, decltype(S), decltype(g)>(ldsp + RING_OFF, g, S, E, TID()); }
                { unsigned char* ws = WSP(); unsigned char* wl = ws + WS_W + (size_t)l * W_LAYER;
                  G_qk g; S_qk S; S.init(bx, (bf16*)(ws + WS_MKV) + (size_t)l * 2048 * 2048, wl + WO_XQ);
                  pg8::EpiAux E{(bf16*)(ws + WS_R1 + R1_WQK), 1.0f};
                  pg8::gemm_phase<pg8::EpiAux, decltype(S), decltype(g)>(ldsp + RING_OFF, g, S, E, TID()); }
                { unsigned char* ws = WSP(); unsigned char* wl = ws + WS_W + (size_t)l * W_LAYER;
                  G_vo g; S_vo S; S.init((bx + 128) % G, wl + WO_XO, (bf16*)(ws + WS_MKV) + (size_t)l * 2048 * 2048);
                  pg8::EpiAux E{(bf16*)(ws + WS_R1 + R1_WVO), 1.0f};
                  pg8::gemm_phase<pg8::EpiAux, decltype(S), decltype(g)>(ldsp + RING_OFF, g, S, E, TID()); }
                REP_SEAM(4);
            }
            SEAM(P + 4);
            if (IN(P + 5)) REP_LOOP(5) {
                unsigned char* ws = WSP();
                G_1024 g; S_xb S; S.init(bx, ws + WS_XB, ws + WS_R1 + R1_WQK);
                pg8::EpiSoftmax E{(bf16*)(ws + WS_R1 + R1_XP), (float*)(ws + WS_SSP), (LAS float*)(ldsp + EPI_SCR_OFF)};
                E.shadow_skip = SHADOW(5);
                pg8::gemm_phase<pg8::EpiSoftmax, decltype(S), decltype(g)>(ldsp + RING_OFF, g, S, E, TID());
                REP_SEAM(5);
            }
            SEAM(P + 5);
            if (IN(P + 6)) REP_LOOP(6) {
                unsigned char* ws = WSP(); float* X = XPTR();
                G_1024 g; S_xb S; S.init(bx, ws + WS_R1 + R1_XP, ws + WS_R1 + R1_WVO);
                pg8::EpiResid<0> E{nullptr, nullptr, (bf16*)(ws + WS_XB), SHADOW(6) ? (float*)(ws + WS_DUMMY) : (float*)(ws + WS_SSP), nullptr, SHADOW(6) ? 0.f : 1.0f};
                E.shadow_skip = SHADOW(6);
                pg8::gemm_phase<pg8::EpiResid<0>, decltype(S), decltype(g)>(ldsp + RING_OFF, g, S, E, TID());
                REP_SEAM(6);
            }
            SEAM(P + 6);
        }
    }
    for (int eb_ = 0; eb_ < PROBE_BARS; ++eb_) GRIDBAR();
    if (IN(PH_FINAL)) {
        unsigned char* ws = WSP(); float* X = XPTR(); const int tid = TID();
        const int lane = tid & 63, wave = __builtin_amdgcn_readfirstlane(tid >> 6);
        const int gw = bx * NWAVES + wave, NGW = G * NWAVES; const float* ssf = (float*)(ws + WS_SSP); const float* gn = INP(25);
        f32x4 gv[4];
#pragma unroll
        for (int j = 0; j < 4; ++j) gv[j] = *((const GAS f32x4*)gn + lane + 64 * j);
        for (int m = gw; m < M; m += NGW) { GAS f32x4* xr = (GAS f32x4*)(X + (size_t)m * DM) + lane; const float rs = pg8::rs_row(ssf, m);
#pragma unroll
            for (int j = 0; j < 4; ++j) xr[64 * j] = xr[64 * j] * rs * gv[j]; }
    }
#undef IN
#undef SEAM
}

static int g_grid = 0;
static bool mega_setup() {
    if (g_grid) return g_grid > 0;
    int dev = 0, cus = 0, per_cu = 0;
    if (hipGetDevice(&dev) != hipSuccess || hipDeviceGetAttribute(&cus, hipDeviceAttributeMultiprocessorCount, dev) != hipSuccess) { g_grid = -1; return false; }
    if (hipFuncSetAttribute((const void*)mega_fwd, hipFuncAttributeMaxDynamicSharedMemorySize, LDS_BYTES) != hipSuccess) { fprintf(stderr, "hipFuncSetAttribute failed\n"); g_grid = -1; return false; }
    if (hipOccupancyMaxActiveBlocksPerMultiprocessor(&per_cu, (const void*)mega_fwd, NWAVES * 64, LDS_BYTES) != hipSuccess || per_cu < 1) { fprintf(stderr, "occupancy query: %d blocks per CU\n", per_cu); (void)hipGetLastError(); g_grid = -1; return false; }
    g_grid = cus;
    if (g_grid != 256) { fprintf(stderr, "kernel_launch: %d CUs; the phase program is laid out for exactly 256: nothing launched\n", g_grid); g_grid = -1; return false; }
    return true;
}
static void mega_launch(void* const* d_in, void* d_out, void* d_ws, hipStream_t stream, int lo, int hi, int li) {
    Args a{};
    for (int i = 0; i < 26; ++i) a.in[i] = (const float*)d_in[i];
    a.out = (float*)d_out; a.ws = (unsigned char*)d_ws; a.ph_lo = lo; a.ph_hi = hi; a.li = li;
    hipLaunchKernelGGL(mega_fwd, dim3(g_grid), dim3(NWAVES * 64), LDS_BYTES, stream, a);
}
extern "C" void kernel_launch(void* const* d_in, const int* in_sizes, int n_in, void* d_out, int out_size, void* d_ws, size_t ws_size, hipStream_t stream) {
    if (!mega_setup()) return;
    if (ws_size < WS_END) { fprintf(stderr, "kernel_launch: workspace too small (%zu < %zu)\n", ws_size, (size_t)WS_END); return; }
    (void)hipMemsetAsync((char*)d_ws + WS_CTL, 0, CTL_ZERO_BYTES, stream);
    mega_launch(d_in, d_out, d_ws, stream, 0, PH_COUNT, 0);
}
```

Before: 1.906 ms.

## Localize layer data per XCD tiles and replace grid barriers with XCD/quad barriers

Intermediate per-row buffers (Q/K/V/U/logf, SwiGLU hidden) move into 256-row contiguous tiles, and workgroups are remapped so each batch's work stays on one XCD. Most grid-wide barriers between phases become XCD-local or 4-workgroup quad barriers. The cross-attention weight-product GEMMs are folded into the attention phase, and their outputs are staged in the output buffer. The final norm now reads the bf16 residual copy. The aim is less global synchronization and better L2 locality, at the cost of tricky barrier correctness and bf16-rounded final output.

```diff
diff --git a/kernel.hip b/kernel.hip
--- a/kernel.hip
+++ b/kernel.hip
@@ -150,6 +150,7 @@
 namespace pg8 {
 constexpr float LOG2E = 1.4426950408889634f;
 constexpr float RMS_EPS = 1e-6f;
+constexpr size_t TILE_BYTES = 1536 * 1024, T_Y = 0, T_K = 512 * 1024, T_V = 768 * 1024, T_U = 1024 * 1024, T_LOGF = 1280 * 1024;
 
 template <int kind, int nM, int nN, size_t sA, size_t sB, size_t batchB = 0>
 struct SchedT {
@@ -157,22 +158,24 @@
     int c; const char* A; const char* B;
     __device__ __forceinline__ void init(int c_, const void* A_, const void* B_) { c = c_; A = (const char*)A_; B = (const char*)B_; }
     __device__ __forceinline__ bool next(int i, Unit& u) const {
-        const int L = i * G + c; if (L >= nwg) return false;
+        const int L = i * G + c; if ((unsigned)L >= (unsigned)nwg) return false;
         if constexpr (kind <= 1) {
             int wgid = L; { constexpr int q = nwg / NXCD, r = nwg % NXCD; const int xcd = wgid % NXCD, off = wgid / NXCD; wgid = (xcd < r ? xcd * (q + 1) : r * (q + 1) + (xcd - r) * q) + off; }
             constexpr int nig = WGM * nN; const int gid = wgid / nig, fm = gid * WGM, gsz = (nM - fm) < WGM ? (nM - fm) : WGM;
             u.pm = fm + ((wgid % nig) % gsz); u.pn = (wgid % nig) / gsz;
             u.a = A + (size_t)u.pm * sA; u.b = B + (size_t)u.pn * sB + (kind == 1 ? (size_t)(u.pm >> 3) * batchB : (size_t)0); u.aux = 0;
         } else if constexpr (kind == 2) {
-            const int b_ = L >> 4, h = (L >> 2) & 3, t4 = L & 3;
+            const int b_ = L & 7, h = (L >> 5) & 3, t4 = (L >> 3) & 3;
             u.pm = b_ * 4 + h; u.pn = t4;
             u.a = A + ((size_t)b_ * 256 * 2048 + (size_t)h * 256) * 2; u.b = B + ((size_t)t4 * 256 * 1024 + (size_t)h * 256) * 2;
-            u.aux = b_ * 1048576 + (h * 256) * 1024 + t4 * 256;
-        } else {
-            const int b_ = L >> 4, h = (L >> 2) & 3, t4 = L & 3;
+            u.aux = b_ * 4194304 + (h * 256) * 1024 + t4 * 256;
+        } else if constexpr (kind == 3) {
+            const int b_ = L & 7, h = (L >> 5) & 3, t4 = (L >> 3) & 3;
             u.pm = t4; u.pn = b_ * 4 + h;
             u.a = A + ((size_t)t4 * 256 * 1024 + (size_t)h * 256) * 2; u.b = B + ((size_t)b_ * 256 * 2048 + 1024 + (size_t)h * 256) * 2;
-            u.aux = b_ * 1048576 + (t4 * 256) * 1024 + h * 256;
+            u.aux = b_ * 4194304 + (t4 * 256) * 1024 + h * 256;
+        } else {
+            u.pm = L & 7; u.pn = L >> 3; u.a = A + (size_t)u.pm * sA; u.b = B + (size_t)u.pn * sB; u.aux = 0;
         }
         return true;
     }
@@ -195,15 +198,16 @@
     bool shadow_skip = false;
     __device__ __forceinline__ void midk(f32x4 (&)[2][2][4][2], const Unit&, int, int, int, int) const {}
     __device__ __forceinline__ void operator()(f32x4 (&acc)[2][2][4][2], const Unit& u, int wr, int wc, int fr, int fq) const {
-        const int row0 = u.pm * BM + wr * 64 + fr, col0 = u.pn * HALF + wc * 32 + 8 * fq;
+        const int rl0 = wr * 64 + fr, col0 = u.pn * HALF + wc * 32 + 8 * fq;
+        bf16_t* Ht = (bf16_t*)((unsigned char*)H + (size_t)u.pm * TILE_BYTES);
 #pragma unroll
         for (int ai = 0; ai < 2; ++ai)
 #pragma unroll
             for (int m = 0; m < 4; ++m) {
-                const int row = row0 + ai * HALF + m * 16;
-                const float rs = rs_row(ss, row);
+                const int rl = rl0 + ai * HALF + m * 16;
+                const float rs = rs_row(ss, u.pm * BM + rl);
                 const f32x4 g0 = acc[ai][0][m][0] * rs, g1 = acc[ai][0][m][1] * rs, u0 = acc[ai][1][m][0] * rs, u1 = acc[ai][1][m][1] * rs;
-                store8(H + (size_t)row * ldh + col0, g0 * sig4(g0) * u0, g1 * sig4(g1) * u1);
+                store8(Ht + (size_t)rl * ldh + col0, g0 * sig4(g0) * u0, g1 * sig4(g1) * u1);
             }
     }
 };
@@ -255,34 +259,35 @@
 
 struct EpiWin {
     static constexpr bool PERM = true; static constexpr int MIDK = 0;
-    bf16_t *Y, *KB, *VB, *UB; float* LOGFT; const float* ss; const float* bfp; float qscale;
+    unsigned char* R1; const float* ss; const float* bfp; float qscale;
     bool shadow_skip = false;
     __device__ __forceinline__ void midk(f32x4 (&)[2][2][4][2], const Unit&, int, int, int, int) const {}
     __device__ __forceinline__ void operator()(f32x4 (&acc)[2][2][4][2], const Unit& u, int wr, int wc, int fr, int fq) const {
-        const int row0 = u.pm * BM + wr * 64 + fr, cw = wc * 32 + 8 * fq; const int pn = u.pn;
+        const int rl0 = wr * 64 + fr, cw = wc * 32 + 8 * fq; const int pn = u.pn;
+        unsigned char* T = R1 + (size_t)u.pm * TILE_BYTES;
 #pragma unroll
         for (int ai = 0; ai < 2; ++ai)
 #pragma unroll
             for (int m = 0; m < 4; ++m) {
-                const int row = row0 + ai * HALF + m * 16;
-                const float rs = rs_row(ss, row);
+                const int rl = rl0 + ai * HALF + m * 16;
+                const float rs = rs_row(ss, u.pm * BM + rl);
                 if (pn < 6) {
                     bf16_t* base; int ld; float sc = rs;
-                    if (pn < 2) { base = Y + pn * BM; ld = 1024; sc = rs * qscale; } else if (pn < 4) { base = KB + (pn - 2) * BM; ld = 512; } else { base = VB + (pn - 4) * BM; ld = 512; }
-#pragma unroll
-                    for (int bj = 0; bj < 2; ++bj) store8(base + (size_t)row * ld + bj * HALF + cw, acc[ai][bj][m][0] * sc, acc[ai][bj][m][1] * sc);
+                    if (pn < 2) { base = (bf16_t*)(T + T_Y) + pn * BM; ld = 1024; sc = rs * qscale; } else if (pn < 4) { base = (bf16_t*)(T + T_K) + (pn - 2) * BM; ld = 512; } else { base = (bf16_t*)(T + T_V) + (pn - 4) * BM; ld = 512; }
+#pragma unroll
+                    for (int bj = 0; bj < 2; ++bj) store8(base + (size_t)rl * ld + bj * HALF + cw, acc[ai][bj][m][0] * sc, acc[ai][bj][m][1] * sc);
                 } else if (pn < 10) {
                     const f32x4 a0 = acc[ai][0][m][0] * rs, a1 = acc[ai][0][m][1] * rs, g0 = acc[ai][1][m][0] * rs, g1 = acc[ai][1][m][1] * rs;
-                    store8(UB + (size_t)row * 512 + (pn - 6) * HALF + cw, a0 * sig4(g0), a1 * sig4(g1));
+                    store8((bf16_t*)(T + T_U) + (size_t)rl * 512 + (pn - 6) * HALF + cw, a0 * sig4(g0), a1 * sig4(g1));
                 } else {
                     if (wc == 0 && fq == 0) {
-                        const int b = row >> 11, t = row & 2047;
+                        float* LF = (float*)(T + T_LOGF);
 #pragma unroll
                         for (int n = 0; n < 2; ++n)
 #pragma unroll
                             for (int e = 0; e < 4; ++e) {
                                 const int h = 4 * n + e; const float z = acc[ai][0][m][n][e] * rs + bfp[h];
-                                LOGFT[(size_t)(b * 8 + h) * 2048 + t] = fminf(z, 0.f) - log1pf(expf(-fabsf(z)));
+                                LF[h * 256 + rl] = fminf(z, 0.f) - log1pf(expf(-fabsf(z)));
                             }
                     }
                 }
@@ -327,7 +332,7 @@
 
 struct EpiSoftmax {
     static constexpr bool PERM = true; static constexpr int MIDK = 0;
-    bf16_t* XP; const float* ss; PG8_LAS float* scr;
+    unsigned char* R1; const float* ss; PG8_LAS float* scr;
     bool shadow_skip = false;
     __device__ __forceinline__ void midk(f32x4 (&)[2][2][4][2], const Unit&, int, int, int, int) const {}
     __device__ __forceinline__ void operator()(f32x4 (&acc)[2][2][4][2], const Unit& u, int wr, int wc, int fr, int fq) const {
@@ -367,7 +372,7 @@
                 if (fq == 0) TS[rl * 4 + wc] = s;
             }
         asm volatile("s_waitcnt lgkmcnt(0)" ::: "memory"); __builtin_amdgcn_s_barrier(); asm volatile("" ::: "memory");
-        bf16_t* xp = XP + (size_t)(u.pm * BM + wr * 64 + fr) * 1024 + col0;
+        bf16_t* xp = (bf16_t*)(R1 + (size_t)u.pm * TILE_BYTES + T_Y) + (size_t)(wr * 64 + fr) * 1024 + col0;
 #pragma unroll
         for (int ai = 0; ai < 2; ++ai)
 #pragma unroll
@@ -391,6 +396,7 @@
 using u32x4=__attribute__((ext_vector_type(4)))unsigned;
 #define ATT_LAS __attribute__((address_space(3)))
 constexpr int BATCH=8,NHEAD=8,SEQ=2048,D=64,QP=1024,KP=512;
+constexpr size_t TILE_BYTES=1536*1024,T_Y=0,T_K=512*1024,T_V=768*1024,T_U=1024*1024,T_LOGF=1280*1024;
 constexpr int NW=8,QBLK=32,QB=QBLK*NW,KVBLK=64,NQB=SEQ/QB;
 __device__ __forceinline__ int crow(int r,int hi){return (r&3)+8*(r>>2)+4*hi;}
 #define SBAR() __builtin_amdgcn_sched_barrier(0)
@@ -454,10 +460,10 @@
     #undef PK
   }
 }
-__device__ __forceinline__ void scan_bias(const float*LOGFT,int bh,char*shm,const int tid){
+__device__ __forceinline__ void scan_bias(const unsigned char*R1,int b,int h,char*shm,const int tid){
   const int lane=tid&63,wid=tid>>6;
   ATT_LAS float*cb=(ATT_LAS float*)(shm+LDS_CB); ATT_LAS float*wt=(ATT_LAS float*)(shm+LDS_WT);
-  const f32x4_t v=*(const f32x4_t*)(LOGFT+(size_t)bh*SEQ+4*tid);
+  const f32x4_t v=*(const f32x4_t*)((const float*)(R1+(size_t)(8*b+wid)*TILE_BYTES+T_LOGF)+h*256+4*lane);
   const float s0=v[0],s1=s0+v[1],s2=s1+v[2],s3=s2+v[3];
   float incl=s3;
   #pragma unroll
@@ -472,19 +478,20 @@
   *(ATT_LAS f32x4_t*)(cb+4*tid)=o4;
   asm volatile("s_waitcnt lgkmcnt(0)\n\ts_barrier":::"memory");
 }
-template<int THRL> __device__ __forceinline__ void attn_unit(int b,int h,int qb,const bf16*Q,const bf16*K,const bf16*V,bf16*O,float*ssa  ,char*shm,const int tid){
+template<int THRL> __device__ __forceinline__ void attn_unit(int b,int h,int qb,const unsigned char*R1,int ocol  ,float*ssa  ,char*shm,const int tid){
   const int lane=tid&63,r32=lane&31,hi=lane>>5; const int wid=__builtin_amdgcn_readfirstlane(tid>>6);
   const long rowbase=(long)b*SEQ; const int q0=qb*QB;
-  const bf16*Qw=Q+(rowbase+q0+wid*QBLK)*QP+h*D;
-  const bf16*Kh=K+rowbase*KP+h*D,*Vh=V+rowbase*KP+h*D;
+  const unsigned char*Tb=R1+(size_t)(8*b)*TILE_BYTES;
+  const bf16*Qw=(const bf16*)(Tb+(size_t)qb*TILE_BYTES+T_Y)+(long)(wid*QBLK)*QP+h*D;
   const unsigned lds0=(unsigned)(uintptr_t)shm;
   float*wsf=(float*)(shm+LDS_WS)+wid*64;
   const ATT_LAS float*cbh=(const ATT_LAS float*)(shm+LDS_CB)+4*hi;
-  const bf16*ksrc=Kh+(long)lane*KP+wid*8;
-  const bf16*vsrc=Vh+(long)(16*(wid&3)+(lane>>2))*KP+(wid>>2)*32+(lane&3)*8;
+  const bf16*ksrc=(const bf16*)(Tb+T_K)+h*D+(long)lane*KP+wid*8;
+  const bf16*vsrc=(const bf16*)(Tb+T_V)+h*D+(long)(16*(wid&3)+(lane>>2))*KP+(wid>>2)*32+(lane&3)*8;
   const unsigned kdst=lds0+LDS_K+wid*1024, vdst=lds0+LDS_V+wid*1024;
-  #define DMA_K(t,slot) glds16(ksrc+(long)(t)*KVBLK*KP,(unsigned)__builtin_amdgcn_readfirstlane(kdst+(slot)))
-  #define DMA_V(t,slot) glds16(vsrc+(long)(t)*KVBLK*KP,(unsigned)__builtin_amdgcn_readfirstlane(vdst+(slot)))
+  #define KVOFF(t) ((size_t)((t)>>2)*(TILE_BYTES/2)+(size_t)((t)&3)*KVBLK*KP)
+  #define DMA_K(t,slot) glds16(ksrc+KVOFF(t),(unsigned)__builtin_amdgcn_readfirstlane(kdst+(slot)))
+  #define DMA_V(t,slot) glds16(vsrc+KVOFF(t),(unsigned)__builtin_amdgcn_readfirstlane(vdst+(slot)))
   const int vb0=(int)(lds0+LDS_V)+((lane>>4)&1)*32+(lane&3)*8+(4*hi+((lane&15)>>2))*64;
   const char*Kbase=shm+LDS_K; bf16x8 kf[8];
   const lds_cptr shm3=(lds_cptr)shm; const lds_cptr kp0=shm3+LDS_K+hi*1024+r32*16; const lds_cptr vp0=shm3+LDS_V+((lane>>4)&1)*32+(lane&3)*8+(4*hi+((lane&15)>>2))*64;
@@ -599,7 +606,7 @@
   float rli[16];
   #pragma unroll
   for(int r=0;r<16;++r)rli[r]=__builtin_amdgcn_rcpf(wsf[32+crow(r,hi)]);
-  bf16*Ow=O+(rowbase+q0+wid*QBLK)*QP+h*D;
+  bf16*Ow=(bf16*)(Tb+(size_t)qb*TILE_BYTES+T_Y)+(long)(wid*QBLK)*QP+h*D+ocol;
   float*ssw=ssa+(rowbase+q0+wid*QBLK)*8+h;
   { bf16*stg=(bf16*)(shm+LDS_OST)+wid*2048;
     #pragma unroll
@@ -617,6 +624,7 @@
   asm volatile("s_waitcnt lgkmcnt(0)\n\ts_barrier":::"memory");
   #undef DMA_K
   #undef DMA_V
+  #undef KVOFF
   #undef CMASK
   #undef ADDB
   #undef START
@@ -637,16 +645,17 @@
   for(int i=0;i<8;++i){const int idx=tid+i*512; if(idx<CONV_W*CONV_C/4)LW[idx]=v[i];}
   __syncthreads();
 }
-__device__ __forceinline__ void conv_unit(int unit,const bf16*UB,const float*cbias,const float*lng,const float*lnb,bf16*Y,char*shm,const int tid){
+__device__ __forceinline__ void conv_unit(int unit,const unsigned char*R1,const float*cbias,const float*lng,const float*lnb,char*shm,const int tid){
   const int lane=tid&63,wid=tid>>6;
   const int b=unit>>6,t0=(unit&63)*CONV_TOK;
+  const unsigned char*Tb=R1+(size_t)(8*b)*TILE_BYTES;
   ATT_LAS u32x4*L=(ATT_LAS u32x4*)(shm+CONV_LDS_U);
   const ATT_LAS f32x4_t*LW=(const ATT_LAS f32x4_t*)(shm+CONV_LDS_W);
   { u32x4 v[8];
     #pragma unroll
     for(int i=0;i<8;++i){const int idx=tid+i*512,row=idx>>6,ch=idx&63,t=t0-(CONV_W-1)+row;
       v[i]=(u32x4){0u,0u,0u,0u};
-      if(idx<CONV_ROWS*64&&t>=0)v[i]=*(const u32x4*)(UB+((size_t)b*SEQ+t)*CONV_C+ch*8);}
+      if(idx<CONV_ROWS*64&&t>=0)v[i]=*(const u32x4*)((const bf16*)(Tb+(size_t)(t>>8)*TILE_BYTES+T_U)+(size_t)(t&255)*CONV_C+ch*8);}
     #pragma unroll
     for(int i=0;i<8;++i){const int idx=tid+i*512; if(idx<CONV_ROWS*64)L[idx]=v[i];} }
   __syncthreads();
@@ -694,7 +703,7 @@
   for(int tt=0;tt<4;++tt){
     u32x4 w; const float r=r2[tt];
     w[0]=cvtpk_s(acc[tt][0]*r,acc[tt][1]*r);w[1]=cvtpk_s(acc[tt][2]*r,acc[tt][3]*r);w[2]=cvtpk_s(acc[tt][4]*r,acc[tt][5]*r);w[3]=cvtpk_s(acc[tt][6]*r,acc[tt][7]*r);
-    *(u32x4*)(Y+((size_t)b*SEQ+t0+wid*4+tt)*QP+CONV_C+8*lane)=w;
+    { const int t=t0+wid*4+tt; *(u32x4*)((bf16*)(Tb+(size_t)(t>>8)*TILE_BYTES+T_Y)+(size_t)(t&255)*QP+CONV_C+8*lane)=w; }
   }
   __syncthreads();
 }
@@ -712,13 +721,12 @@
 constexpr size_t WS_MKV = 132 * MiB;
 constexpr size_t WS_MEMB = 148 * MiB;
 constexpr size_t WS_R1 = 152 * MiB;
-constexpr size_t R1_H = 0;
-constexpr size_t R1_Y = 0, R1_KB = 32 * MiB, R1_VB = 48 * MiB, R1_UB = 64 * MiB, R1_LOGF = 80 * MiB;
-constexpr size_t R1_XP = 0, R1_WQK = 64 * MiB, R1_WVO = 80 * MiB;
+constexpr size_t DOUT_WQK = 0, DOUT_WVO = 2 * MiB, DOUT_BATCH = 8 * MiB;
 constexpr size_t WS_SSP = 99 * MiB;
 constexpr size_t WS_DUMMY = 248 * MiB, WS_SSA = 249 * MiB;
 constexpr size_t WS_END = 250 * MiB;
 constexpr int CW_BAR = 4096;
+constexpr int CW_QUAD = 16384;
 constexpr size_t CTL_SSM = 256 * 1024;
 constexpr int RING_OFF = 0, RING_BYTES = 131072;
 constexpr int EPI_SCR_OFF = RING_BYTES;
@@ -753,7 +761,7 @@
 struct XcdBarrier { unsigned* bar; unsigned x; volatile LAS unsigned* st; };
 __device__ __forceinline__ XcdBarrier xcd_barrier_post(unsigned* bar, volatile LAS unsigned* st) {
     XcdBarrier b; b.bar = bar; b.x = xb_xcc_id(); b.st = st;
-    if (threadIdx.x == 0) (void)xb_add(&bar[XB_XCNT(b.x)], 1u);
+    if (threadIdx.x == 0) { const unsigned rank = xb_add(&bar[XB_XCNT(b.x)], 1u); st[2] = b.x; st[3] = rank; }
     return b;
 }
 __device__ __forceinline__ void xcd_barrier_complete(unsigned* bar, unsigned x, unsigned& nloc, unsigned& nx) {
@@ -798,6 +806,33 @@
     __syncthreads();
 }
 
+__device__ __forceinline__ void xcd_local_barrier(unsigned* bar, unsigned x) {
+    asm volatile("s_waitcnt vmcnt(0)" ::: "memory");
+    __syncthreads();
+    if (threadIdx.x == 0) {
+        __builtin_amdgcn_s_waitcnt(0);
+        const unsigned old = xb_add(&bar[XB_XSUB(x)], 1u), gen = old / 32u;
+        if (old + 1u == (gen + 1u) * 32u) xb_add(&bar[XB_XGEN(x)], 1u);
+        else XB_SPIN(xb_ld(&bar[XB_XGEN(x)]) == gen, bar);
+        __builtin_amdgcn_fence(__ATOMIC_ACQUIRE, "agent");
+        asm volatile("s_waitcnt vmcnt(0)" ::: "memory");
+    }
+    __syncthreads();
+}
+__device__ __forceinline__ void quad_barrier(unsigned* bar, unsigned* qw) {
+    asm volatile("s_waitcnt vmcnt(0)" ::: "memory");
+    __syncthreads();
+    if (threadIdx.x == 0) {
+        __builtin_amdgcn_s_waitcnt(0);
+        const unsigned old = xb_add(&qw[0], 1u), gen = old / 4u;
+        if (old + 1u == (gen + 1u) * 4u) xb_add(&qw[64], 1u);
+        else XB_SPIN(xb_ld(&qw[64]) == gen, bar);
+        __builtin_amdgcn_fence(__ATOMIC_ACQUIRE, "agent");
+        asm volatile("s_waitcnt vmcnt(0)" ::: "memory");
+    }
+    __syncthreads();
+}
+
 __device__ __forceinline__ float wave_sum(float v) { return wave_sum64(v); }
 __device__ __forceinline__ void tr_item(const float* W, int ldw, int col0, int nvalid, int k0, const float* gain, int gsplit, const float* gain2, bf16* WT, int ldt, int drow0, LAS float* scr, int lane) {
 #pragma unroll 8
@@ -839,7 +874,7 @@
     if (lane == 0) *ssp = s;
 }
 
-struct Args { const float* in[26]; float* out; unsigned char* ws; int ph_lo, ph_hi, li, pad; };
+struct Args { const float* in[26]; float* out; unsigned char* ws; };
 
 enum { PH_PRO = 0, PH_L0 = 1, PH_PER_LAYER = 9, PH_FINAL = PH_L0 + 2 * PH_PER_LAYER, PH_COUNT = PH_FINAL + 1 };
 
@@ -848,10 +883,11 @@
 #define XPTR() ({ float* x_ = args.out; asm volatile("" : "+s"(x_)); x_; })
 #define TID() ({ int w_ = wid_s; asm volatile("" : "+s"(w_)); int t_ = (w_ << 6) | (int)__builtin_amdgcn_mbcnt_hi(~0u, __builtin_amdgcn_mbcnt_lo(~0u, 0u)); asm volatile("" : "+v"(t_)); t_; })
 
-constexpr size_t T1K = (size_t)256 * 1024 * 2, TFF = (size_t)256 * 2816 * 2;
+constexpr size_t T1K = (size_t)256 * 1024 * 2, TFF = (size_t)256 * 2816 * 2, TLB = pg8::TILE_BYTES;
 using G_1024 = pg8::Gemm<1024, 1024, 1024>; using G_down = pg8::Gemm<2816, 2816, 2816>; using G_qk = pg8::Gemm<2048, 1024, 256>; using G_vo = pg8::Gemm<1024, 2048, 256>;
-using S_up = pg8::SchedT<0, 64, 22, T1K, T1K>; using S_mkv = pg8::SchedT<0, 8, 8, T1K, T1K>; using S_down = pg8::SchedT<0, 64, 4, TFF, TFF>; using S_win = pg8::SchedT<0, 64, 11, T1K, T1K>;
-using S_sq = pg8::SchedT<0, 64, 4, T1K, T1K>; using S_xb = pg8::SchedT<1, 64, 4, T1K, T1K, (size_t)1024 * 1024 * 2>; using S_qk = pg8::SchedT<2, 128, 1, 0, 0>; using S_vo = pg8::SchedT<3, 128, 1, 0, 0>;
+using S_up = pg8::SchedT<0, 64, 22, T1K, T1K>; using S_mkv = pg8::SchedT<4, 8, 8, T1K, T1K>; using S_down = pg8::SchedT<0, 64, 4, TLB, TFF>; using S_win = pg8::SchedT<0, 64, 11, T1K, T1K>;
+using S_wout = pg8::SchedT<0, 64, 4, TLB, T1K>; using S_xs = pg8::SchedT<1, 64, 4, T1K, T1K, DOUT_BATCH>; using S_xpv = pg8::SchedT<1, 64, 4, TLB, T1K, DOUT_BATCH>;
+using S_qk = pg8::SchedT<2, 128, 1, 0, 0>; using S_vo = pg8::SchedT<3, 128, 1, 0, 0>;
 
 #ifndef PROBE_MASK
 #define PROBE_MASK 0
@@ -868,10 +904,24 @@
 #ifndef PROBE_NOCONV
 #define PROBE_NOCONV 0
 #endif
+#ifndef FORCE_GLOBAL
+#define FORCE_GLOBAL 0
+#endif
 #define NREP(k) (((PROBE_MASK >> (k)) & 1) ? (PROBE_REPS + 1) : 1)
 #define REP_LOOP(k) _Pragma("unroll 1") for (int rep_ = 0; rep_ < NREP(k); ++rep_)
 #define SHADOW(k) (NREP(k) > 1 && rep_ + 1 < NREP(k))
 #define REP_SEAM(k) do { if (SHADOW(k)) GRIDBAR(); } while (0)
+
+#define WSP() ({ unsigned char* w_ = args.ws; asm volatile("" : "+s"(w_)); w_; })
+#define INP(i) ({ int i_ = __builtin_amdgcn_readfirstlane(i); asm volatile("" : "+s"(i_)); args.in[i_]; })
+#define XPTR() ({ float* x_ = args.out; asm volatile("" : "+s"(x_)); x_; })
+#define TID() ({ int w_ = wid_s; asm volatile("" : "+s"(w_)); int t_ = (w_ << 6) | (int)__builtin_amdgcn_mbcnt_hi(~0u, __builtin_amdgcn_mbcnt_lo(~0u, 0u)); asm volatile("" : "+v"(t_)); t_; })
+#define MISCW(k) (*({ unsigned o_ = MISC_OFF + 4 * (k); asm volatile("" : "+s"(o_)); (volatile LAS unsigned*)(ldsp + o_); }))
+#define BXP() ((int)__builtin_amdgcn_readfirstlane((int)MISCW(13)))
+#define BARW() ((unsigned*)(WSP() + WS_CTL) + CW_BAR)
+#define GRIDBAR() do { XcdBarrier bar_; bar_.bar = BARW(); bar_.x = xb_xcc_id(); bar_.st = &MISCW(8); xcd_barrier(bar_); } while (0)
+#define XCDBAR() do { if (MISCW(12)) xcd_local_barrier(BARW(), MISCW(10)); else GRIDBAR(); } while (0)
+#define QUADBAR() do { if (MISCW(12)) { unsigned* bw_ = BARW(); quad_barrier(bw_, bw_ - CW_BAR + CW_QUAD + 128 * (MISCW(10) * 8 + (MISCW(11) & 7))); } else GRIDBAR(); } while (0)
 
 __global__ void __launch_bounds__(NWAVES * 64, 2) mega_fwd(Args args) {
     extern __shared__ __attribute__((aligned(16))) unsigned char lds[];
@@ -881,16 +931,10 @@
     const int wid_s = __builtin_amdgcn_readfirstlane(threadIdx.x >> 6);
     for (int u = threadIdx.x; u < (LDS_BYTES - LDSCTL_OFF) / 4; u += NWAVES * 64) ((LAS unsigned*)(ldsp + LDSCTL_OFF))[u] = 0u;
     __syncthreads();
-    (void)xcd_barrier_post((unsigned*)(args.ws + WS_CTL) + CW_BAR + args.li * XCD_BAR_WORDS, MISC + 8);
-#define PHLO() ({ int i_ = 0; asm volatile("" : "+s"(i_)); (&args.ph_lo)[i_]; })
-#define PHHI() ({ int i_ = 1; asm volatile("" : "+s"(i_)); (&args.ph_lo)[i_]; })
-#define PHLI() ({ int i_ = 2; asm volatile("" : "+s"(i_)); (&args.ph_lo)[i_]; })
-#define IN(k) (PHLO() <= (k) && (k) < PHHI())
-#define GRIDBAR() do { XcdBarrier bar_; bar_.bar = (unsigned*)(WSP() + WS_CTL) + CW_BAR + PHLI() * XCD_BAR_WORDS; bar_.x = xb_xcc_id(); bar_.st = MISC + 8; xcd_barrier(bar_); } while (0)
-#define SEAM(k) do { if (IN(k) && IN((k) + 1)) { XcdBarrier bar_; bar_.bar = (unsigned*)(WSP() + WS_CTL) + CW_BAR + PHLI() * XCD_BAR_WORDS; bar_.x = xb_xcc_id(); bar_.st = MISC + 8; xcd_barrier(bar_); } } while (0)
+    (void)xcd_barrier_post((unsigned*)(args.ws + WS_CTL) + CW_BAR, MISC + 8);
     constexpr float QSCALE = 0.125f * 1.4426950408889634f, XSCALE = 0.0625f * 1.4426950408889634f;
 
-    if (IN(PH_PRO)) REP_LOOP(9) {
+    REP_LOOP(9) {
         unsigned char* ws = WSP(); const int tid = TID();
         const int lane = tid & 63, wave = __builtin_amdgcn_readfirstlane(tid >> 6);
         const int gw = bx * NWAVES + wave, NGW = G * NWAVES;
@@ -960,121 +1004,128 @@
         }
         REP_SEAM(9);
     }
-    SEAM(PH_PRO);
+    GRIDBAR();
+    if (threadIdx.x == 0) {
+        unsigned* bw = BARW(); bool ok = !FORCE_GLOBAL;
+        for (int j = 0; j < 16; ++j) ok = ok && (xb_ld(&bw[XB_XCNT(j)]) == (j < 8 ? 32u : 0u));
+        MISCW(12) = ok ? 1u : 0u; MISCW(13) = ok ? (MISCW(11) * 8u + MISCW(10)) : (unsigned)bx;
+    }
+    __syncthreads();
 
 #pragma unroll 1
     for (int l = 0; l < NLAYER; ++l) {
-        const int P = PH_L0 + l * PH_PER_LAYER;
 #pragma unroll 1
         for (int f = 0; f < 2; ++f) {
-            const int pu = P + (f ? 7 : 0), pd = pu + 1;
-            if (IN(pu)) REP_LOOP(0) {
-                unsigned char* ws = WSP(); unsigned char* wl = ws + WS_W + (size_t)l * W_LAYER;
-                G_1024 g; S_up S; S.init(bx, ws + WS_XB, wl + (f ? WO_2A : WO_1A));
-                pg8::EpiSwiGLU E{(bf16*)(ws + WS_R1 + R1_H), (float*)(ws + WS_SSP)};
+            REP_LOOP(0) {
+                unsigned char* ws = WSP(); unsigned char* wl = ws + WS_W + (size_t)l * W_LAYER; const int bxp = BXP();
+                G_1024 g; S_up S; S.init(bxp, ws + WS_XB, wl + (f ? WO_2A : WO_1A));
+                pg8::EpiSwiGLU E{(bf16*)(ws + WS_R1), (float*)(ws + WS_SSP)};
                 pg8::gemm_phase<pg8::EpiSwiGLU, decltype(S), decltype(g)>(ldsp + RING_OFF, g, S, E, TID());
                 if (l == 0 && f == 0) {
 #pragma unroll 1
                     for (int l2 = 0; l2 < NLAYER; ++l2) {
                         unsigned char* ws2 = WSP();
-                        S_mkv S2; S2.init((bx + 128 - 64 * l2) % G, ws2 + WS_MEMB, ws2 + WS_W + (size_t)l2 * W_LAYER + WO_XKV);
+                        S_mkv S2; S2.init(bxp - 128 - 64 * l2, ws2 + WS_MEMB, ws2 + WS_W + (size_t)l2 * W_LAYER + WO_XKV);
                         pg8::EpiRowScale E2{(bf16*)(ws2 + WS_MKV) + (size_t)l2 * 2048 * 2048, (float*)(ws2 + CTL_SSM), 1.0f};
                         pg8::gemm_phase<pg8::EpiRowScale, decltype(S2), decltype(g)>(ldsp + RING_OFF, g, S2, E2, TID());
                     }
                 }
                 REP_SEAM(0);
             }
-            SEAM(pu);
-            if (IN(pd)) REP_LOOP(1) {
-                unsigned char* ws = WSP(); unsigned char* wl = ws + WS_W + (size_t)l * W_LAYER; float* X = XPTR();
-                G_down g; S_down S; S.init(bx, ws + WS_R1 + R1_H, wl + (f ? WO_2B : WO_1B));
-                pg8::EpiResid<0> E{(l == 0 && f == 0) ? INP(0) : (const float*)nullptr, (l == NLAYER - 1 && f == 1 && !SHADOW(1)) ? X : (float*)nullptr, (bf16*)(ws + WS_XB), SHADOW(1) ? (float*)(ws + WS_DUMMY) : (float*)(ws + WS_SSP), nullptr, SHADOW(1) ? 0.f : 0.5f};
+            QUADBAR();
+            REP_LOOP(1) {
+                unsigned char* ws = WSP(); unsigned char* wl = ws + WS_W + (size_t)l * W_LAYER;
+                G_down g; S_down S; S.init(BXP(), ws + WS_R1, wl + (f ? WO_2B : WO_1B));
+                pg8::EpiResid<0> E{(l == 0 && f == 0) ? INP(0) : (const float*)nullptr, nullptr, (bf16*)(ws + WS_XB), SHADOW(1) ? (float*)(ws + WS_DUMMY) : (float*)(ws + WS_SSP), nullptr, SHADOW(1) ? 0.f : 0.5f};
                 E.shadow_skip = SHADOW(1);
                 pg8::gemm_phase<pg8::EpiResid<0>, decltype(S), decltype(g)>(ldsp + RING_OFF, g, S, E, TID());
                 REP_SEAM(1);
             }
-            SEAM(pd);
             if (f == 1) break;
-            if (IN(P + 2)) REP_LOOP(2) {
-                unsigned char* ws = WSP(); unsigned char* wl = ws + WS_W + (size_t)l * W_LAYER; unsigned char* R1 = ws + WS_R1;
-                G_1024 g; S_win S; S.init(bx, ws + WS_XB, wl + WO_IN);
-                pg8::EpiWin E{(bf16*)(R1 + R1_Y), (bf16*)(R1 + R1_KB), (bf16*)(R1 + R1_VB), (bf16*)(R1 + R1_UB), (float*)(R1 + R1_LOGF), (float*)(ws + WS_SSP), INP(8) + l * 8, QSCALE};
+            QUADBAR();
+            REP_LOOP(2) {
+                unsigned char* ws = WSP(); unsigned char* wl = ws + WS_W + (size_t)l * W_LAYER;
+                G_1024 g; S_win S; S.init(BXP(), ws + WS_XB, wl + WO_IN);
+                pg8::EpiWin E{ws + WS_R1, (float*)(ws + WS_SSP), INP(8) + l * 8, QSCALE};
                 pg8::gemm_phase<pg8::EpiWin, decltype(S), decltype(g)>(ldsp + RING_OFF, g, S, E, TID());
                 REP_SEAM(2);
             }
-            SEAM(P + 2);
-            if (IN(P + 3)) REP_LOOP(3) {
-                unsigned char* ws = WSP(); unsigned char* R1 = ws + WS_R1;
+            XCDBAR();
+            REP_LOOP(3) {
+                unsigned char* ws = WSP(); unsigned char* R1 = ws + WS_R1; const int bxp = BXP();
                 char* shm = (char*)lds + RING_OFF;
-                const int vcu = (G % 8 == 0) ? (bx % 8) * (G / 8) + bx / 8 : bx;
+                const int vcu = (bxp & 7) * 32 + (bxp >> 3);
                 const int bh = vcu >> 2, s4 = vcu & 3;
-                attn_body::bf16* YB = (attn_body::bf16*)(R1 + R1_Y); const attn_body::bf16* KB = (const attn_body::bf16*)(R1 + R1_KB); const attn_body::bf16* VB = (const attn_body::bf16*)(R1 + R1_VB);
                 float* ssa = SHADOW(3) ? (float*)(ws + WS_DUMMY) : (float*)(ws + WS_SSA);
-                attn_body::bf16* OB = SHADOW(3) ? YB + 512 : YB;
                 if (!(SHADOW(3) && PROBE_NOATT)) {
-                attn_body::scan_bias((const float*)(R1 + R1_LOGF), bh, shm, TID());
+                attn_body::scan_bias(R1, bh >> 3, bh & 7, shm, TID());
 #pragma unroll 1
-                for (int iu = 0; iu < 2; ++iu) attn_body::attn_unit<8>(bh >> 3, bh & 7, iu ? 7 - s4 : s4, YB, KB, VB, OB, ssa, shm, TID());
+                for (int iu = 0; iu < 2; ++iu) attn_body::attn_unit<8>(bh >> 3, bh & 7, iu ? 7 - s4 : s4, R1, SHADOW(3) ? 512 : 0, ssa, shm, TID());
                 __syncthreads();
                 }
                 if (!(SHADOW(3) && PROBE_NOCONV)) {
                     attn_body::conv_stage_w(INP(9) + (size_t)l * 31 * 512, shm, TID());
 #pragma unroll 1
-                    for (int iu = 0; iu < 2; ++iu) attn_body::conv_unit(2 * bx + iu, (const attn_body::bf16*)(R1 + R1_UB), INP(10) + l * 512, INP(11) + l * 512, INP(12) + l * 512, YB, shm, TID());
+                    for (int iu = 0; iu < 2; ++iu) attn_body::conv_unit(2 * vcu + iu, R1, INP(10) + l * 512, INP(11) + l * 512, INP(12) + l * 512, shm, TID());
                 }
+                { unsigned char* ws2 = WSP(); unsigned char* wl = ws2 + WS_W + (size_t)l * W_LAYER;
+                  G_qk g; S_qk S; S.init(bxp, (bf16*)(ws2 + WS_MKV) + (size_t)l * 2048 * 2048, wl + WO_XQ);
+                  pg8::EpiAux E{(bf16*)((unsigned char*)XPTR() + DOUT_WQK), 1.0f};
+                  pg8::gemm_phase<pg8::EpiAux, decltype(S), decltype(g)>(ldsp + RING_OFF, g, S, E, TID()); }
+                { unsigned char* ws2 = WSP(); unsigned char* wl = ws2 + WS_W + (size_t)l * W_LAYER;
+                  G_vo g; S_vo S; S.init(bxp - 128, wl + WO_XO, (bf16*)(ws2 + WS_MKV) + (size_t)l * 2048 * 2048);
+                  pg8::EpiAux E{(bf16*)((unsigned char*)XPTR() + DOUT_WVO), 1.0f};
+                  pg8::gemm_phase<pg8::EpiAux, decltype(S), decltype(g)>(ldsp + RING_OFF, g, S, E, TID()); }
                 REP_SEAM(3);
             }
-            SEAM(P + 3);
-            if (IN(P + 4)) REP_LOOP(4) {
-                { unsigned char* ws = WSP(); unsigned char* wl = ws + WS_W + (size_t)l * W_LAYER; float* X = XPTR();
-                  G_1024 g; S_sq S; S.init(bx, ws + WS_R1 + R1_Y, wl + WO_OUT);
-                  pg8::EpiResid<8> E{nullptr, nullptr, (bf16*)(ws + WS_XB), SHADOW(4) ? (float*)(ws + WS_DUMMY) : (float*)(ws + WS_SSP), (float*)(ws + WS_SSA), SHADOW(4) ? 0.f : 1.0f};
-                  pg8::gemm_phase<pg8::EpiResid<8>, decltype(S), decltype(g)>(ldsp + RING_OFF, g, S, E, TID()); }
-                { unsigned char* ws = WSP(); unsigned char* wl = ws + WS_W + (size_t)l * W_LAYER;
-                  G_qk g; S_qk S; S.init(bx, (bf16*)(ws + WS_MKV) + (size_t)l * 2048 * 2048, wl + WO_XQ);
-                  pg8::EpiAux E{(bf16*)(ws + WS_R1 + R1_WQK), 1.0f};
-                  pg8::gemm_phase<pg8::EpiAux, decltype(S), decltype(g)>(ldsp + RING_OFF, g, S, E, TID()); }
-                { unsigned char* ws = WSP(); unsigned char* wl = ws + WS_W + (size_t)l * W_LAYER;
-                  G_vo g; S_vo S; S.init((bx + 128) % G, wl + WO_XO, (bf16*)(ws + WS_MKV) + (size_t)l * 2048 * 2048);
-                  pg8::EpiAux E{(bf16*)(ws + WS_R1 + R1_WVO), 1.0f};
-                  pg8::gemm_phase<pg8::EpiAux, decltype(S), decltype(g)>(ldsp + RING_OFF, g, S, E, TID()); }
+            XCDBAR();
+            REP_LOOP(4) {
+                unsigned char* ws = WSP(); unsigned char* wl = ws + WS_W + (size_t)l * W_LAYER;
+                G_1024 g; S_wout S; S.init(BXP(), ws + WS_R1 + pg8::T_Y, wl + WO_OUT);
+                pg8::EpiResid<8> E{nullptr, nullptr, (bf16*)(ws + WS_XB), SHADOW(4) ? (float*)(ws + WS_DUMMY) : (float*)(ws + WS_SSP), (float*)(ws + WS_SSA), SHADOW(4) ? 0.f : 1.0f};
+                pg8::gemm_phase<pg8::EpiResid<8>, decltype(S), decltype(g)>(ldsp + RING_OFF, g, S, E, TID());
                 REP_SEAM(4);
             }
-            SEAM(P + 4);
-            if (IN(P + 5)) REP_LOOP(5) {
+            QUADBAR();
+            REP_LOOP(5) {
                 unsigned char* ws = WSP();
-                G_1024 g; S_xb S; S.init(bx, ws + WS_XB, ws + WS_R1 + R1_WQK);
-                pg8::EpiSoftmax E{(bf16*)(ws + WS_R1 + R1_XP), (float*)(ws + WS_SSP), (LAS float*)(ldsp + EPI_SCR_OFF)};
+                G_1024 g; S_xs S; S.init(BXP(), ws + WS_XB, (unsigned char*)XPTR() + DOUT_WQK);
+                pg8::EpiSoftmax E{ws + WS_R1, (float*)(ws + WS_SSP), (LAS float*)(ldsp + EPI_SCR_OFF)};
                 E.shadow_skip = SHADOW(5);
                 pg8::gemm_phase<pg8::EpiSoftmax, decltype(S), decltype(g)>(ldsp + RING_OFF, g, S, E, TID());
                 REP_SEAM(5);
             }
-            SEAM(P + 5);
-            if (IN(P + 6)) REP_LOOP(6) {
-                unsigned char* ws = WSP(); float* X = XPTR();
-                G_1024 g; S_xb S; S.init(bx, ws + WS_R1 + R1_XP, ws + WS_R1 + R1_WVO);
+            QUADBAR();
+            REP_LOOP(6) {
+                unsigned char* ws = WSP();
+                G_1024 g; S_xpv S; S.init(BXP(), ws + WS_R1 + pg8::T_Y, (unsigned char*)XPTR() + DOUT_WVO);
                 pg8::EpiResid<0> E{nullptr, nullptr, (bf16*)(ws + WS_XB), SHADOW(6) ? (float*)(ws + WS_DUMMY) : (float*)(ws + WS_SSP), nullptr, SHADOW(6) ? 0.f : 1.0f};
                 E.shadow_skip = SHADOW(6);
                 pg8::gemm_phase<pg8::EpiResid<0>, decltype(S), decltype(g)>(ldsp + RING_OFF, g, S, E, TID());
                 REP_SEAM(6);
             }
-            SEAM(P + 6);
+            QUADBAR();
         }
-    }
+        if (l + 1 < NLAYER) QUADBAR();
+    }
+    XCDBAR();
     for (int eb_ = 0; eb_ < PROBE_BARS; ++eb_) GRIDBAR();
-    if (IN(PH_FINAL)) {
-        unsigned char* ws = WSP(); float* X = XPTR(); const int tid = TID();
+    {
+        unsigned char* ws = WSP(); float* X = XPTR(); const int tid = TID(); const int bxp = BXP();
         const int lane = tid & 63, wave = __builtin_amdgcn_readfirstlane(tid >> 6);
-        const int gw = bx * NWAVES + wave, NGW = G * NWAVES; const float* ssf = (float*)(ws + WS_SSP); const float* gn = INP(25);
+        const int row0 = (8 * (bxp & 7) + ((bxp >> 3) & 7)) * 256 + (bxp >> 6) * 64 + wave * 8;
+        const float* ssf = (float*)(ws + WS_SSP); const float* gn = INP(25); const bf16* XB = (const bf16*)(ws + WS_XB);
         f32x4 gv[4];
 #pragma unroll
         for (int j = 0; j < 4; ++j) gv[j] = *((const GAS f32x4*)gn + lane + 64 * j);
-        for (int m = gw; m < M; m += NGW) { GAS f32x4* xr = (GAS f32x4*)(X + (size_t)m * DM) + lane; const float rs = pg8::rs_row(ssf, m);
-#pragma unroll
-            for (int j = 0; j < 4; ++j) xr[64 * j] = xr[64 * j] * rs * gv[j]; }
-    }
-#undef IN
-#undef SEAM
+#pragma unroll 2
+        for (int r = 0; r < 8; ++r) { const int m = row0 + r; const float rs = pg8::rs_row(ssf, m);
+            const GAS unsigned long long* xr = (const GAS unsigned long long*)(XB + (size_t)m * DM) + lane; GAS f32x4* orow = (GAS f32x4*)(X + (size_t)m * DM) + lane;
+#pragma unroll
+            for (int j = 0; j < 4; ++j) { const unsigned long long w = xr[64 * j]; const unsigned lo = (unsigned)w, hi = (unsigned)(w >> 32);
+                f32x4 v = (f32x4){__uint_as_float(lo << 16), __uint_as_float(lo & 0xffff0000u), __uint_as_float(hi << 16), __uint_as_float(hi & 0xffff0000u)};
+                orow[64 * j] = v * rs * gv[j]; } }
+    }
 }
 
 static int g_grid = 0;
@@ -1088,15 +1139,15 @@
     if (g_grid != 256) { fprintf(stderr, "kernel_launch: %d CUs; the phase program is laid out for exactly 256: nothing launched\n", g_grid); g_grid = -1; return false; }
     return true;
 }
-static void mega_launch(void* const* d_in, void* d_out, void* d_ws, hipStream_t stream, int lo, int hi, int li) {
+static void mega_launch(void* const* d_in, void* d_out, void* d_ws, hipStream_t stream) {
     Args a{};
     for (int i = 0; i < 26; ++i) a.in[i] = (const float*)d_in[i];
-    a.out = (float*)d_out; a.ws = (unsigned char*)d_ws; a.ph_lo = lo; a.ph_hi = hi; a.li = li;
+    a.out = (float*)d_out; a.ws = (unsigned char*)d_ws;
     hipLaunchKernelGGL(mega_fwd, dim3(g_grid), dim3(NWAVES * 64), LDS_BYTES, stream, a);
 }
 extern "C" void kernel_launch(void* const* d_in, const int* in_sizes, int n_in, void* d_out, int out_size, void* d_ws, size_t ws_size, hipStream_t stream) {
     if (!mega_setup()) return;
     if (ws_size < WS_END) { fprintf(stderr, "kernel_launch: workspace too small (%zu < %zu)\n", ws_size, (size_t)WS_END); return; }
     (void)hipMemsetAsync((char*)d_ws + WS_CTL, 0, CTL_ZERO_BYTES, stream);
-    mega_launch(d_in, d_out, d_ws, stream, 0, PH_COUNT, 0);
-}
+    mega_launch(d_in, d_out, d_ws, stream);
+}
```

Result: faster. 1.800 ms (-5.5%).
